# Kernel optimization log

Measured on AMD Instinct MI355X. Metric: run time of the kernel, lower is better.

Reference implementation:

```python
"""Hybrid diffusion / flow-matching backbone over latent tokens with a context prefix.

Inputs:
  x      (BATCH, SEQ, D_MODEL)      noisy latent tokens, flattened grid (row = t // GRID_W, col = t % GRID_W)
  c      (BATCH, D_MODEL)           conditioning vector (timestep + pooled condition)
  ctx    (BATCH, CTX_LEN, D_MODEL)  context tokens (un-noised prefix of the same trunk)
  c_ctx  (D_MODEL,)                 learned constant modulation vector for context tokens
  plus per-layer weights.
Output:
  (BATCH, SEQ, D_MODEL) latent stream after DEPTH layers and a final RMSNorm.

Layer i uses token mixer (i mod 3): 0 = gated GQA with QK-RMSNorm and 2-D axial rotary,
1 = gated 2-D neighbourhood attention with relative position bias, 2 = gated multi-head
latent attention with a decoupled 2-D rotary key. Each layer is one adaLN-modulated,
pre-RMSNorm, gated-residual sub-layer; the mixer branch carries a SiLU gate path.
"""
import jax, jax.numpy as jnp
from jax import lax

D_MODEL = 1024
BATCH = 4
SEQ = 8192
DEPTH = 4

GRID_W = 64
CTX_LEN = 256
N_MIXERS = 3
Q_BLOCK = 128
ROPE_THETA = 10000.0
NORM_EPS = 1e-6

GQA_HEAD_DIM = 128
GQA_HEADS = D_MODEL // GQA_HEAD_DIM
GQA_KV_HEADS = GQA_HEADS // 4
GQA_GROUP = GQA_HEADS // GQA_KV_HEADS
GQA_WIDTH = GQA_HEADS * GQA_HEAD_DIM
GQA_KV_WIDTH = GQA_KV_HEADS * GQA_HEAD_DIM
GQA_PROJ = 2 * GQA_WIDTH + 2 * GQA_KV_WIDTH

NA_HEAD_DIM = 64
NA_HEADS = D_MODEL // NA_HEAD_DIM
NA_WIDTH = NA_HEADS * NA_HEAD_DIM
NA_KH = 8
NA_KW = 16
NA_PROJ = 4 * NA_WIDTH

MLA_HEADS = 8
MLA_Q_LORA = 512
MLA_KV_LORA = 256
MLA_NOPE = 128
MLA_ROPE = 64
MLA_V = 128
MLA_WIDTH = MLA_HEADS * MLA_V
MLA_PROJ = MLA_Q_LORA + MLA_KV_LORA + MLA_ROPE + MLA_WIDTH


def rms_norm(x, g):
    xf = x.astype(jnp.float32)
    y = xf * lax.rsqrt(jnp.mean(xf * xf, axis=-1, keepdims=True) + NORM_EPS)
    return (y * g.astype(jnp.float32)).astype(x.dtype)


def axial_rope_tables(n_tok, rot_dim):
    n_freq = rot_dim // 4
    inv = ROPE_THETA ** (-jnp.arange(n_freq, dtype=jnp.float32) / n_freq)
    t = jnp.arange(n_tok)
    row = (t // GRID_W).astype(jnp.float32)
    col = (t % GRID_W).astype(jnp.float32)
    ang_r = row[:, None] * inv
    ang_c = col[:, None] * inv
    ang = jnp.concatenate([ang_r, ang_r, ang_c, ang_c], axis=-1)
    return jnp.cos(ang), jnp.sin(ang)


def apply_axial_rope(x, cos, sin):
    n_freq = x.shape[-1] // 4
    bshape = (cos.shape[0],) + (1,) * (x.ndim - 3) + (cos.shape[1],)
    xs = x.reshape(x.shape[:-1] + (2, 2, n_freq))
    rot = jnp.concatenate([-xs[..., 1:2, :], xs[..., 0:1, :]], axis=-2).reshape(x.shape)
    return x * cos.reshape(bshape).astype(x.dtype) + rot * sin.reshape(bshape).astype(x.dtype)


def blocked_attention(q, k, v, scale):
    b, n_q = q.shape[:2]
    nb = n_q // Q_BLOCK
    qb = jnp.moveaxis(q.reshape((b, nb, Q_BLOCK) + q.shape[2:]), 1, 0)

    def one_block(q_blk):
        s = jnp.einsum('bqkgd,bnkd->bkgqn', q_blk, k, preferred_element_type=jnp.float32) * scale
        p = jax.nn.softmax(s, axis=-1).astype(v.dtype)
        return jnp.einsum('bkgqn,bnkd->bqkgd', p, v)

    o = lax.map(one_block, qb)
    return jnp.moveaxis(o, 0, 1).reshape((b, n_q) + o.shape[3:])


def gqa_axial_mixer(h_lat, h_ctx, w_in, q_g, k_g, w_out, cos, sin, need_ctx):
    def project(h):
        b, n = h.shape[:2]
        q, k, v, g = jnp.split(h @ w_in, [GQA_WIDTH, GQA_WIDTH + GQA_KV_WIDTH, GQA_WIDTH + 2 * GQA_KV_WIDTH], axis=-1)
        q = rms_norm(q.reshape(b, n, GQA_KV_HEADS, GQA_GROUP, GQA_HEAD_DIM), q_g)
        k = rms_norm(k.reshape(b, n, GQA_KV_HEADS, GQA_HEAD_DIM), k_g)
        v = v.reshape(b, n, GQA_KV_HEADS, GQA_HEAD_DIM)
        return q, k, v, g

    q_l, k_l, v_l, g_l = project(h_lat)
    q_c, k_c, v_c, g_c = project(h_ctx)
    q_l = apply_axial_rope(q_l, cos, sin)
    k_l = apply_axial_rope(k_l, cos, sin)
    scale = GQA_HEAD_DIM ** -0.5
    o_l = blocked_attention(q_l, jnp.concatenate([k_c, k_l], axis=1), jnp.concatenate([v_c, v_l], axis=1), scale)
    y_l = (o_l.reshape(h_lat.shape[:2] + (GQA_WIDTH,)) * jax.nn.silu(g_l)) @ w_out
    if not need_ctx:
        return y_l, None
    o_c = blocked_attention(q_c, k_c, v_c, scale)
    y_c = (o_c.reshape(h_ctx.shape[:2] + (GQA_WIDTH,)) * jax.nn.silu(g_c)) @ w_out
    return y_l, y_c


def neighbourhood_mixer(h_lat, h_ctx, w_in, rpb, w_out, need_ctx):
    b, n = h_lat.shape[:2]
    rows = n // GRID_W
    kh = min(NA_KH, rows)
    kw = NA_KW

    def project(h):
        q, k, v, g = jnp.split(h @ w_in, [NA_WIDTH, 2 * NA_WIDTH, 3 * NA_WIDTH], axis=-1)
        sh = h.shape[:2] + (NA_HEADS, NA_HEAD_DIM)
        return q.reshape(sh), k.reshape(sh), v.reshape(sh), g

    q_l, k_l, v_l, g_l = project(h_lat)
    q_c, k_c, v_c, g_c = project(h_ctx)
    grid = (b, rows, GRID_W, NA_HEADS, NA_HEAD_DIM)
    qg, kg, vg = q_l.reshape(grid), k_l.reshape(grid), v_l.reshape(grid)
    scale = NA_HEAD_DIM ** -0.5
    row_start = jnp.clip(jnp.arange(rows) - kh // 2, 0, rows - kh)
    col_idx = jnp.clip(jnp.arange(GRID_W) - kw // 2, 0, GRID_W - kw)[:, None] + jnp.arange(kw)
    col_off = col_idx - jnp.arange(GRID_W)[:, None] + (NA_KW - 1)

    def row_block(r):
        rs = row_start[r]
        q_r = lax.dynamic_index_in_dim(qg, r, axis=1, keepdims=False)
        k_win = lax.dynamic_slice_in_dim(kg, rs, kh, axis=1)[:, :, col_idx]
        v_win = lax.dynamic_slice_in_dim(vg, rs, kh, axis=1)[:, :, col_idx]
        row_off = rs + jnp.arange(kh) - r + (NA_KH - 1)
        bias = rpb[:, row_off[None, :, None], col_off[:, None, :]]
        s_loc = jnp.einsum('bqhd,biqjhd->bhqij', q_r, k_win, preferred_element_type=jnp.float32) * scale + bias
        s_ctx = jnp.einsum('bqhd,bchd->bhqc', q_r, k_c, preferred_element_type=jnp.float32) * scale
        s = jnp.concatenate([s_loc.reshape(b, NA_HEADS, GRID_W, kh * kw), s_ctx], axis=-1)
        p = jax.nn.softmax(s, axis=-1).astype(v_l.dtype)
        p_loc = p[..., :kh * kw].reshape(b, NA_HEADS, GRID_W, kh, kw)
        p_ctx = p[..., kh * kw:]
        return jnp.einsum('bhqij,biqjhd->bqhd', p_loc, v_win) + jnp.einsum('bhqc,bchd->bqhd', p_ctx, v_c)

    o = lax.map(row_block, jnp.arange(rows))
    o = jnp.moveaxis(o, 0, 1).reshape(b, n, NA_WIDTH)
    y_l = (o * jax.nn.silu(g_l)) @ w_out
    if not need_ctx:
        return y_l, None
    o_c = blocked_attention(q_c[:, :, :, None, :], k_c, v_c, scale)
    y_c = (o_c.reshape(h_ctx.shape[:2] + (NA_WIDTH,)) * jax.nn.silu(g_c)) @ w_out
    return y_l, y_c


def mla_mixer(h_lat, h_ctx, w_in, q_g, kv_g, w_uq, w_ukv, w_out, cos, sin, need_ctx):
    def project(h, use_rope):
        b, n = h.shape[:2]
        c_q, c_kv, k_r, g = jnp.split(h @ w_in, [MLA_Q_LORA, MLA_Q_LORA + MLA_KV_LORA, MLA_Q_LORA + MLA_KV_LORA + MLA_ROPE], axis=-1)
        q = (rms_norm(c_q, q_g) @ w_uq).reshape(b, n, MLA_HEADS, MLA_NOPE + MLA_ROPE)
        kv = (rms_norm(c_kv, kv_g) @ w_ukv).reshape(b, n, MLA_HEADS, MLA_NOPE + MLA_V)
        q_nope, q_rope = q[..., :MLA_NOPE], q[..., MLA_NOPE:]
        k_nope, v = kv[..., :MLA_NOPE], kv[..., MLA_NOPE:]
        k_r = k_r[:, :, None, :]
        if use_rope:
            q_rope = apply_axial_rope(q_rope, cos, sin)
            k_r = apply_axial_rope(k_r, cos, sin)
        q = jnp.concatenate([q_nope, q_rope], axis=-1)
        k = jnp.concatenate([k_nope, jnp.broadcast_to(k_r, (b, n, MLA_HEADS, MLA_ROPE))], axis=-1)
        return q, k, v, g

    q_l, k_l, v_l, g_l = project(h_lat, True)
    q_c, k_c, v_c, g_c = project(h_ctx, False)
    scale = (MLA_NOPE + MLA_ROPE) ** -0.5
    o_l = blocked_attention(q_l[:, :, :, None, :], jnp.concatenate([k_c, k_l], axis=1), jnp.concatenate([v_c, v_l], axis=1), scale)
    y_l = (o_l.reshape(h_lat.shape[:2] + (MLA_WIDTH,)) * jax.nn.silu(g_l)) @ w_out
    if not need_ctx:
        return y_l, None
    o_c = blocked_attention(q_c[:, :, :, None, :], k_c, v_c, scale)
    y_c = (o_c.reshape(h_ctx.shape[:2] + (MLA_WIDTH,)) * jax.nn.silu(g_c)) @ w_out
    return y_l, y_c


def setup_inputs(seed: int = 0) -> dict:
    key = jax.random.key(seed)
    ks = jax.random.split(key, 24)
    f32 = jnp.float32
    D = D_MODEL
    n_a = len(range(0, DEPTH, N_MIXERS))
    n_b = len(range(1, DEPTH, N_MIXERS))
    n_c = len(range(2, DEPTH, N_MIXERS))

    def dense(k, shape):
        return jax.random.normal(k, shape, f32) * shape[-2] ** -0.5

    def gain(k, shape):
        return 1.0 + 0.05 * jax.random.normal(k, shape, f32)

    return {
        'x': jax.random.normal(ks[0], (BATCH, SEQ, D), f32),
        'c': jax.random.normal(ks[1], (BATCH, D), f32),
        'ctx': jax.random.normal(ks[2], (BATCH, CTX_LEN, D), f32),
        'c_ctx': jax.random.normal(ks[3], (D,), f32),
        'mod_w': 0.5 * dense(ks[4], (DEPTH, D, 3 * D)),
        'mod_b': 0.01 * jax.random.normal(ks[5], (DEPTH, 3 * D), f32),
        'norm_g': gain(ks[6], (DEPTH, D)),
        'final_g': gain(ks[7], (D,)),
        'ga_w_in': dense(ks[8], (n_a, D, GQA_PROJ)),
        'ga_q_g': gain(ks[9], (n_a, GQA_HEAD_DIM)),
        'ga_k_g': gain(ks[10], (n_a, GQA_HEAD_DIM)),
        'ga_w_out': dense(ks[11], (n_a, GQA_WIDTH, D)),
        'na_w_in': dense(ks[12], (n_b, D, NA_PROJ)),
        'na_rpb': 0.1 * jax.random.normal(ks[13], (n_b, NA_HEADS, 2 * NA_KH - 1, 2 * NA_KW - 1), f32),
        'na_w_out': dense(ks[14], (n_b, NA_WIDTH, D)),
        'mla_w_in': dense(ks[15], (n_c, D, MLA_PROJ)),
        'mla_q_g': gain(ks[16], (n_c, MLA_Q_LORA)),
        'mla_kv_g': gain(ks[17], (n_c, MLA_KV_LORA)),
        'mla_w_uq': dense(ks[18], (n_c, MLA_Q_LORA, MLA_HEADS * (MLA_NOPE + MLA_ROPE))),
        'mla_w_ukv': dense(ks[19], (n_c, MLA_KV_LORA, MLA_HEADS * (MLA_NOPE + MLA_V))),
        'mla_w_out': dense(ks[20], (n_c, MLA_WIDTH, D)),
    }


def reference(x, c, ctx, c_ctx, mod_w, mod_b, norm_g, final_g,
              ga_w_in, ga_q_g, ga_k_g, ga_w_out,
              na_w_in, na_rpb, na_w_out,
              mla_w_in, mla_q_g, mla_kv_g, mla_w_uq, mla_w_ukv, mla_w_out):
    n_lat = x.shape[1]
    cos_a, sin_a = axial_rope_tables(n_lat, GQA_HEAD_DIM)
    cos_m, sin_m = axial_rope_tables(n_lat, MLA_ROPE)
    xc = ctx
    for i in range(DEPTH):
        kind, j = i % N_MIXERS, i // N_MIXERS
        need_ctx = i < DEPTH - 1
        shift, scale, gate = jnp.split(jax.nn.silu(c) @ mod_w[i] + mod_b[i], 3, axis=-1)
        shift_c, scale_c, gate_c = jnp.split(jax.nn.silu(c_ctx) @ mod_w[i] + mod_b[i], 3, axis=-1)
        h = rms_norm(x, norm_g[i]) * (1.0 + scale[:, None]) + shift[:, None]
        hc = rms_norm(xc, norm_g[i]) * (1.0 + scale_c) + shift_c
        if kind == 0:
            y, yc = gqa_axial_mixer(h, hc, ga_w_in[j], ga_q_g[j], ga_k_g[j], ga_w_out[j], cos_a, sin_a, need_ctx)
        elif kind == 1:
            y, yc = neighbourhood_mixer(h, hc, na_w_in[j], na_rpb[j], na_w_out[j], need_ctx)
        else:
            y, yc = mla_mixer(h, hc, mla_w_in[j], mla_q_g[j], mla_kv_g[j], mla_w_uq[j], mla_w_ukv[j], mla_w_out[j], cos_m, sin_m, need_ctx)
        x = x + gate[:, None] * y
        if need_ctx:
            xc = xc + gate_c * yc
    return rms_norm(x, final_g)
```

## Files before the change

kernel.hip:

```cpp
#include <hip/hip_runtime.h>
#include <hip/hip_cooperative_groups.h>
#include <cstdio>
#include <cstring>
namespace cg = cooperative_groups;

#define LAS __attribute__((address_space(3)))
typedef unsigned short bf16_t;
typedef short bf16x8 __attribute__((ext_vector_type(8)));
typedef short s16x4 __attribute__((ext_vector_type(4)));
typedef float f32x4 __attribute__((ext_vector_type(4)));
typedef float f32x16 __attribute__((ext_vector_type(16)));
typedef unsigned u32x4 __attribute__((ext_vector_type(4)));
typedef unsigned u32x2 __attribute__((ext_vector_type(2)));

constexpr int NB = 4, SEQ = 8192, CTX = 256, DM = 1024, TPB = SEQ + CTX, T = NB * TPB;
constexpr int DEPTH = 4;
constexpr float EPS = 1e-6f;
constexpr int NTHREADS = 512;
constexpr int LDS_BYTES = 131072;

constexpr size_t OFF_XSC = 0;
constexpr size_t OFF_HB = OFF_XSC + (size_t)NB * CTX * DM * 4;
constexpr size_t OFF_PJ = OFF_HB + (size_t)T * DM * 2;
constexpr size_t OFF_QM = OFF_PJ + (size_t)T * 4096 * 2;
constexpr size_t OFF_W = OFF_QM + (size_t)T * 1536 * 2;
constexpr size_t W_GA_IN = 0, W_GA_OUT = W_GA_IN + 2ull * 2560 * 1024, W_NA_IN = W_GA_OUT + 2ull * 1024 * 1024, W_NA_OUT = W_NA_IN + 4096ull * 1024,
                 W_ML_IN = W_NA_OUT + 1024ull * 1024, W_ML_UQ = W_ML_IN + 2048ull * 1024, W_ML_UKV = W_ML_UQ + 1536ull * 512, W_ML_OUT = W_ML_UKV + 2048ull * 256,
                 W_END = W_ML_OUT + 1024ull * 1024;
constexpr size_t OFF_MODP = OFF_W + W_END * 2;
constexpr size_t OFF_MOD = OFF_MODP + 16ull * 4 * 5 * 3072 * 4;
constexpr size_t OFF_TABA = OFF_MOD + 4ull * 5 * 3072 * 4;
constexpr size_t OFF_TABM = OFF_TABA + 128ull * 32 * 8;
constexpr size_t WS_END = OFF_TABM + 128ull * 16 * 8;

struct WDesc { const float* src; unsigned long long dst; int K, N, Npad, tile0; };
struct Op { int type, i0, i1, i2; unsigned long long p0, p1, p2, p3; };
enum { OP_PRE = 0, OP_MODFIN, OP_NORM, OP_GEMM_BF, OP_GEMM_RES, OP_GQA_POST, OP_ATT_GQA, OP_ATT_NA, OP_MLA_POST1, OP_MLA_POST2, OP_ATT_MLA, OP_FINAL, OP_GEMM_BF_NOSYNC };
constexpr int MAXOPS = 40, NWD = 10;
struct Params {
  const float *x, *c, *ctx, *c_ctx, *mod_w, *mod_b, *norm_g, *final_g, *ga_q_g, *ga_k_g, *na_rpb, *mla_q_g, *mla_kv_g;
  float* out; char* ws;
  WDesc wd[NWD];
  int nops, ntiles_w;
  Op ops[MAXOPS];
};

__device__ const float INV_A[32] = {1.000000000e+00f, 7.498942614e-01f, 5.623413324e-01f, 4.216965139e-01f, 3.162277639e-01f, 2.371373773e-01f, 1.778279394e-01f, 1.333521307e-01f, 1.000000015e-01f, 7.498941571e-02f, 5.623413250e-02f, 4.216965288e-02f, 3.162277490e-02f, 2.371373773e-02f, 1.778279431e-02f, 1.333521493e-02f, 9.999999776e-03f, 7.498941850e-03f, 5.623413250e-03f, 4.216964822e-03f, 3.162277630e-03f, 2.371373586e-03f, 1.778279431e-03f, 1.333521446e-03f, 1.000000047e-03f, 7.498942432e-04f, 5.623413017e-04f, 4.216965172e-04f, 3.162277571e-04f, 2.371373703e-04f, 1.778279402e-04f, 1.333521504e-04f};
__device__ const float INV_M[16] = {1.000000000e+00f, 5.623413324e-01f, 3.162277639e-01f, 1.778279394e-01f, 1.000000015e-01f, 5.623413250e-02f, 3.162277490e-02f, 1.778279431e-02f, 9.999999776e-03f, 5.623413250e-03f, 3.162277630e-03f, 1.778279431e-03f, 1.000000047e-03f, 5.623413017e-04f, 3.162277571e-04f, 1.778279402e-04f};

__device__ __forceinline__ float bf2f(short b) { return __uint_as_float(((unsigned)(unsigned short)b) << 16); }
__device__ __forceinline__ unsigned cvtpk(float lo, float hi) { unsigned r; asm volatile("v_cvt_pk_bf16_f32 %0, %1, %2" : "=v"(r) : "v"(lo), "v"(hi)); return r; }
__device__ __forceinline__ bf16x8 pack8(const float* v) { u32x4 w = {cvtpk(v[0], v[1]), cvtpk(v[2], v[3]), cvtpk(v[4], v[5]), cvtpk(v[6], v[7])}; return *reinterpret_cast<bf16x8*>(&w); }
__device__ __forceinline__ float silu_f(float g) { return g * __builtin_amdgcn_rcpf(1.f + __builtin_amdgcn_exp2f(-g * 1.4426950408889634f)); }
__device__ __forceinline__ float wave_sum(float v) {
#pragma unroll
  for (int o = 32; o >= 1; o >>= 1) v += __shfl_xor(v, o);
  return v;
}
__device__ __forceinline__ const float* res_src(const Params& p, int layer, int row) {
  const int b = row / TPB, j = row - b * TPB;
  if (j < CTX) return (layer == 0 ? p.ctx : (const float*)(p.ws + OFF_XSC)) + ((size_t)b * CTX + j) * DM;
  return (layer == 0 ? p.x : (const float*)p.out) + ((size_t)b * SEQ + (j - CTX)) * DM;
}
__device__ __forceinline__ float* res_dst(const Params& p, int row) {
  const int b = row / TPB, j = row - b * TPB;
  if (j < CTX) return (float*)(p.ws + OFF_XSC) + ((size_t)b * CTX + j) * DM;
  return p.out + ((size_t)b * SEQ + (j - CTX)) * DM;
}

namespace pg8 {
constexpr int BM = 256, BK = 64, HALF = 128, HTB = HALF * BK * 2, STAGE_BYTES = 8 * HTB, NXCD = 8, WGM = 8;
__device__ __forceinline__ int lds_byte(int r, int c) { const int st = (r >> 4) * 2 + (c >> 5), rr = r & 15, cc = c & 31, ob = rr * 64 + cc * 2; return st * 1024 + (ob ^ (((ob >> 9) & 1) << 5)); }
__device__ __forceinline__ void stage_rc(int b, int& R, int& C) { const int st = b / 1024, sb = b % 1024, swz = sb ^ (((sb >> 9) & 1) << 5); R = (st >> 1) * 16 + swz / 64; C = (st & 1) * 32 + (swz % 64) / 2; }
__device__ __forceinline__ int perm32(int rho) { const int n = rho >> 4, i = rho & 15; return 8 * (i >> 2) + 4 * n + (i & 3); }
struct Unit { int pm, pn; };
struct Gemm { const bf16_t* A; const bf16_t* Bt; int M, N, K, lda; };
struct StaticOrder {
  int nM, nN, nwg, G, c;
  __device__ void init(int M, int N, int G_, int c_) { nM = M / BM; nN = N / BM; nwg = nM * nN; G = G_; c = c_; }
  __device__ bool next(int i, Unit& u) const {
    const long L = (long)i * G + c; if (L >= nwg) return false;
    int wgid = (int)L; { const int q = nwg / NXCD, r = nwg % NXCD, xcd = wgid % NXCD, off = wgid / NXCD; wgid = (xcd < r ? xcd * (q + 1) : r * (q + 1) + (xcd - r) * q) + off; }
    const int nig = WGM * nN, gid = wgid / nig, fm = gid * WGM, gsz = (nM - fm) < WGM ? (nM - fm) : WGM;
    u.pm = fm + ((wgid % nig) % gsz); u.pn = (wgid % nig) / gsz; return true;
  }
};
struct EpiBf16 {
  static constexpr bool PERM = true;
  bf16_t* O; int ldc;
  __device__ __forceinline__ void operator()(const f32x4 (&acc)[2][2][4][2], const Unit& u, int wr, int wc, int fr, int fq) const {
    const int row0 = u.pm * BM + wr * 64 + fr, col0 = u.pn * BM + wc * 32 + 8 * fq;
#pragma unroll
    for (int ai = 0; ai < 2; ++ai)
#pragma unroll
      for (int m = 0; m < 4; ++m) { bf16_t* rowp = O + (size_t)(row0 + ai * HALF + m * 16) * ldc + col0;
#pragma unroll
        for (int bj = 0; bj < 2; ++bj) { const f32x4 v0 = acc[ai][bj][m][0], v1 = acc[ai][bj][m][1];
          u32x4 w; w.x = cvtpk(v0[0], v0[1]); w.y = cvtpk(v0[2], v0[3]); w.z = cvtpk(v1[0], v1[1]); w.w = cvtpk(v1[2], v1[3]);
          *(u32x4*)(rowp + bj * HALF) = w; } }
  }
};
struct EpiResid {
  static constexpr bool PERM = false;
  const float* res_lat; const float* res_ctx; float* out_lat; float* out_ctx; const float* mod;
  __device__ __forceinline__ void operator()(const f32x4 (&acc)[2][2][4][2], const Unit& u, int wr, int wc, int fr, int fq) const {
    const int b = u.pm / 33, lt = u.pm - b * 33;
    const float* rb; float* ob; const float* g;
    if (lt == 0) { rb = res_ctx + (size_t)b * CTX * DM; ob = out_ctx + (size_t)b * CTX * DM; g = mod + 4 * 3072 + 2048; }
    else { const size_t o = ((size_t)b * SEQ + (size_t)(lt - 1) * 256) * DM; rb = res_lat + o; ob = out_lat + o; g = mod + b * 3072 + 2048; }
    const int lr0 = wr * 64 + fr, col0 = u.pn * BM + wc * 32 + 4 * fq;
    f32x4 gv[2][2];
#pragma unroll
    for (int bj = 0; bj < 2; ++bj)
#pragma unroll
      for (int n = 0; n < 2; ++n) gv[bj][n] = *(const f32x4*)(g + col0 + bj * HALF + n * 16);
#pragma unroll
    for (int ai = 0; ai < 2; ++ai)
#pragma unroll
      for (int m = 0; m < 4; ++m) { const size_t ro = (size_t)(lr0 + ai * HALF + m * 16) * DM + col0;
#pragma unroll
        for (int bj = 0; bj < 2; ++bj)
#pragma unroll
          for (int n = 0; n < 2; ++n) { const f32x4 r = *(const f32x4*)(rb + ro + bj * HALF + n * 16);
            *(f32x4*)(ob + ro + bj * HALF + n * 16) = r + gv[bj][n] * acc[ai][bj][m][n]; } }
  }
};

template <class Epi>
__device__ __forceinline__ void gemm_phase(LAS unsigned char* lds, const Gemm g, const StaticOrder& S, const Epi& E, const int tid) {
  const int wid = __builtin_amdgcn_readfirstlane(tid >> 6), lane = tid & 63, wr = wid >> 2, wc = wid & 3, fr = lane & 15, fq = lane >> 4;
  const int K = g.K, nt = K / BK, lda = g.lda;
  unsigned voffA[2], voffB[2];
#pragma unroll
  for (int i = 0; i < 2; ++i) { int R, C; stage_rc(tid * 16 + i * 8192, R, C); const int Rb = Epi::PERM ? ((R & ~31) + perm32(R & 31)) : R;
    voffA[i] = (unsigned)(R * lda + C) * 2u; voffB[i] = (unsigned)(Rb * K + C) * 2u; }
  const size_t kstep = (size_t)(BK * 2);
  const size_t hstepA = (size_t)HALF * lda * 2, hstepB = (size_t)HALF * K * 2;
  const size_t tstepA = 2 * hstepA, tstepB = 2 * hstepB;
  const unsigned ldsw = (unsigned)wid * 1024u;
  const int aoff = lds_byte(wr * 64 + fr, fq * 8), boff = lds_byte(wc * 32 + fr, fq * 8);
#define PG8_SA(b, h) (((b) * 2 + (h)) * HTB)
#define PG8_SB(b, h) ((4 + (b) * 2 + (h)) * HTB)
#define PG8_STAGE(bufoff, gbase, voff) do { _Pragma("unroll") for (int _i = 0; _i < 2; ++_i) \
    __builtin_amdgcn_global_load_lds((const unsigned*)((const char*)(gbase) + (voff)[_i]), (LAS unsigned*)(lds + (bufoff) + ldsw + _i * 8192), 16, 0, 0); } while (0)
#define PG8_LDA(dst, b, h) do { _Pragma("unroll") for (int m = 0; m < 4; ++m) _Pragma("unroll") for (int k = 0; k < 2; ++k) dst[m][k] = *(const LAS bf16x8*)(lds + PG8_SA(b, h) + aoff + m * 2048 + k * 1024); } while (0)
#define PG8_LDB(dst, b, h) do { _Pragma("unroll") for (int n = 0; n < 2; ++n) _Pragma("unroll") for (int k = 0; k < 2; ++k) dst[n][k] = *(const LAS bf16x8*)(lds + PG8_SB(b, h) + boff + n * 2048 + k * 1024); } while (0)
#define PG8_MMA(ai, bj, At, Bt) do { __builtin_amdgcn_s_setprio(1); _Pragma("unroll") for (int m = 0; m < 4; ++m) _Pragma("unroll") for (int n = 0; n < 2; ++n) _Pragma("unroll") for (int k = 0; k < 2; ++k) \
    acc[ai][bj][m][n] = __builtin_amdgcn_mfma_f32_16x16x32_bf16(Bt[n][k], At[m][k], acc[ai][bj][m][n], 0, 0, 0); __builtin_amdgcn_s_setprio(0); } while (0)
#define PG8_WAIT_V(n) asm volatile("s_waitcnt vmcnt(" #n ")" ::: "memory")
#define PG8_WAIT_L(n) asm volatile("s_waitcnt lgkmcnt(" #n ")" ::: "memory")
#define PG8_BAR __builtin_amdgcn_s_barrier()
#define PG8_SCHED __builtin_amdgcn_sched_barrier(0)
  Unit cur, nxt; int ui = 0;
  if (!S.next(0, cur)) return;
  f32x4 acc[2][2][4][2];
#pragma unroll
  for (int a = 0; a < 2; ++a)
#pragma unroll
    for (int b = 0; b < 2; ++b)
#pragma unroll
      for (int m = 0; m < 4; ++m)
#pragma unroll
        for (int n = 0; n < 2; ++n) acc[a][b][m][n] = (f32x4){0.f, 0.f, 0.f, 0.f};
  bf16x8 At[4][2], B0[2][2], B1[2][2];
  const char* cA = (const char*)g.A + (size_t)cur.pm * tstepA; const char* cB = (const char*)g.Bt + (size_t)cur.pn * tstepB;
  PG8_STAGE(PG8_SB(0, 0), cB, voffB); PG8_STAGE(PG8_SA(0, 0), cA, voffA); PG8_STAGE(PG8_SB(0, 1), cB + hstepB, voffB); PG8_STAGE(PG8_SA(0, 1), cA + hstepA, voffA);
  if (wr == 1) PG8_BAR;
  PG8_WAIT_V(4); PG8_BAR;
  PG8_STAGE(PG8_SB(1, 0), cB + kstep, voffB); PG8_STAGE(PG8_SA(1, 0), cA + kstep, voffA); PG8_STAGE(PG8_SB(1, 1), cB + hstepB + kstep, voffB);
  PG8_WAIT_V(6); PG8_BAR;
  for (;;) {
    const bool has_next = S.next(ui + 1, nxt);
    const char* nA = has_next ? (const char*)g.A + (size_t)nxt.pm * tstepA : cA; const char* nB = has_next ? (const char*)g.Bt + (size_t)nxt.pn * tstepB : cB;
    for (int t = 0; t < nt; t += 2) {
      const bool last = (t == nt - 2);
      const char* a1 = cA + (size_t)(t + 1) * kstep;
      const char* a2 = last ? nA : cA + (size_t)(t + 2) * kstep; const char* b2 = last ? nB : cB + (size_t)(t + 2) * kstep;
      const char* a3 = a2 + kstep; const char* b3 = b2 + kstep;
      PG8_LDB(B0, 0, 0); PG8_SCHED; PG8_LDA(At, 0, 0); PG8_STAGE(PG8_SA(1, 1), a1 + hstepA, voffA);
      PG8_WAIT_L(8); PG8_BAR; PG8_WAIT_L(0); PG8_MMA(0, 0, At, B0); PG8_BAR; PG8_SCHED;
      PG8_LDB(B1, 0, 1); PG8_STAGE(PG8_SB(0, 0), b2, voffB);
      PG8_BAR; PG8_WAIT_L(0); PG8_MMA(0, 1, At, B1); PG8_BAR;
      PG8_LDA(At, 0, 1); PG8_STAGE(PG8_SA(0, 0), a2, voffA);
      PG8_BAR; PG8_WAIT_L(0); PG8_MMA(1, 0, At, B0); PG8_BAR; PG8_SCHED;
      PG8_STAGE(PG8_SB(0, 1), b2 + hstepB, voffB);
      PG8_WAIT_V(6); PG8_BAR; PG8_MMA(1, 1, At, B1); PG8_BAR;
      PG8_LDB(B0, 1, 0); PG8_SCHED; PG8_LDA(At, 1, 0); PG8_STAGE(PG8_SA(0, 1), a2 + hstepA, voffA);
      PG8_WAIT_L(8); PG8_BAR; PG8_WAIT_L(0); PG8_MMA(0, 0, At, B0); PG8_BAR; PG8_SCHED;
      PG8_LDB(B1, 1, 1); PG8_STAGE(PG8_SB(1, 0), b3, voffB);
      PG8_BAR; PG8_WAIT_L(0); PG8_MMA(0, 1, At, B1); PG8_BAR;
      PG8_LDA(At, 1, 1); PG8_STAGE(PG8_SA(1, 0), a3, voffA);
      PG8_BAR; PG8_WAIT_L(0); PG8_MMA(1, 0, At, B0); PG8_BAR; PG8_SCHED;
      PG8_STAGE(PG8_SB(1, 1), b3 + hstepB, voffB);
      PG8_WAIT_V(6); PG8_BAR; PG8_MMA(1, 1, At, B1); PG8_BAR;
    }
    E(acc, cur, wr, wc, fr, fq);
    if (!has_next) break;
#pragma unroll
    for (int a = 0; a < 2; ++a)
#pragma unroll
      for (int b = 0; b < 2; ++b)
#pragma unroll
        for (int m = 0; m < 4; ++m)
#pragma unroll
          for (int n = 0; n < 2; ++n) acc[a][b][m][n] = (f32x4){0.f, 0.f, 0.f, 0.f};
    cur = nxt; cA = nA; cB = nB; ++ui;
  }
  PG8_WAIT_V(0);
  if (wr == 0) PG8_BAR;
  PG8_BAR;
#undef PG8_SA
#undef PG8_SB
#undef PG8_STAGE
#undef PG8_LDA
#undef PG8_LDB
#undef PG8_MMA
#undef PG8_WAIT_V
#undef PG8_WAIT_L
#undef PG8_BAR
#undef PG8_SCHED
}
}

#define SBAR() __builtin_amdgcn_sched_barrier(0)
__device__ __forceinline__ int crow(int r, int hi) { return (r & 3) + 8 * (r >> 2) + 4 * hi; }
constexpr float THR = 8.f;
template <int DQK> struct ScaleOf;
template <> struct ScaleOf<64> { static constexpr float v = 0.125f; };
template <> struct ScaleOf<128> { static constexpr float v = 0.088388347648318440f; };
template <> struct ScaleOf<192> { static constexpr float v = 0.072168783648703220f; };

template <int DQK>
__device__ __forceinline__ void partialSM(f32x16& p0, f32x16& p1, float& m_reg, float& mn, float& alpha) {
  constexpr float SCALE = ScaleOf<DQK>::v, C = SCALE * 1.4426950408889634f;
  float pmax = p0[0];
#pragma unroll
  for (int r = 1; r < 16; ++r) pmax = fmaxf(pmax, p0[r]);
#pragma unroll
  for (int r = 0; r < 16; ++r) pmax = fmaxf(pmax, p1[r]);
  { auto rr = __builtin_amdgcn_permlane32_swap(__float_as_uint(pmax), __float_as_uint(pmax), false, false);
    pmax = fmaxf(__uint_as_float(rr[0]), __uint_as_float(rr[1])); }
  if (__builtin_expect(__all(pmax - m_reg <= THR / SCALE), 1)) { mn = m_reg; alpha = 1.f; }
  else { mn = fmaxf(m_reg, pmax); alpha = __builtin_amdgcn_exp2f((m_reg - mn) * C); m_reg = mn; }
  const float mnC = -mn * C;
#pragma unroll
  for (int r = 0; r < 16; ++r) p0[r] = fmaf(p0[r], C, mnC);
#pragma unroll
  for (int r = 0; r < 16; ++r) p1[r] = fmaf(p1[r], C, mnC);
#pragma unroll
  for (int r = 0; r < 16; ++r) p0[r] = __builtin_amdgcn_exp2f(p0[r]);
}
__device__ __forceinline__ void finishSM(f32x16& p0, f32x16& p1, float alpha, float& l_reg, bf16x8& pa0, bf16x8& pa1, bf16x8& pa2, bf16x8& pa3) {
#pragma unroll
  for (int r = 0; r < 16; ++r) p1[r] = __builtin_amdgcn_exp2f(p1[r]);
  float ps = 0;
#pragma unroll
  for (int r = 0; r < 16; ++r) ps += p0[r];
#pragma unroll
  for (int r = 0; r < 16; ++r) ps += p1[r];
  { auto rr = __builtin_amdgcn_permlane32_swap(__float_as_uint(ps), __float_as_uint(ps), false, false);
    ps = __uint_as_float(rr[0]) + __uint_as_float(rr[1]); }
  l_reg = l_reg * alpha + ps;
#define PK4(P, BASE, OUT) do { unsigned a0 = cvtpk(P[BASE + 0], P[BASE + 1]), a1 = cvtpk(P[BASE + 2], P[BASE + 3]);   \
    unsigned b0 = cvtpk(P[BASE + 4], P[BASE + 5]), b1 = cvtpk(P[BASE + 6], P[BASE + 7]);                              \
    auto r0 = __builtin_amdgcn_permlane32_swap(a0, b0, false, false); auto r1 = __builtin_amdgcn_permlane32_swap(a1, b1, false, false); \
    u32x4 w = {r0[0], r1[0], r0[1], r1[1]}; OUT = *reinterpret_cast<bf16x8*>(&w); } while (0)
  PK4(p0, 0, pa0); PK4(p0, 8, pa1); PK4(p1, 0, pa2); PK4(p1, 8, pa3);
#undef PK4
}
template <int DQK>
__device__ __forceinline__ void qkt(f32x16& p0, f32x16& p1, const char* Ks, const bf16x8* qr, int r32, int hi) {
  constexpr int RB = DQK * 2;
  p0 = f32x16{}; p1 = f32x16{};
#pragma unroll
  for (int d0 = 0; d0 < DQK / 16; ++d0) { const int cb = (d0 * 16 + hi * 8) * 2;
    bf16x8 b0 = *reinterpret_cast<const bf16x8*>(Ks + r32 * RB + (cb ^ ((r32 & 7) << 4)));
    bf16x8 b1 = *reinterpret_cast<const bf16x8*>(Ks + (32 + r32) * RB + (cb ^ ((r32 & 7) << 4)));
    p0 = __builtin_amdgcn_mfma_f32_32x32x16_bf16(b0, qr[d0], p0, 0, 0, 0);
    p1 = __builtin_amdgcn_mfma_f32_32x32x16_bf16(b1, qr[d0], p1, 0, 0, 0); }
}
template <int NCB> __device__ __forceinline__ int v_st(int k, int c) { const int kk = (k & ~0xC) | ((k & 4) << 1) | ((k & 8) >> 1); return ((kk >> 3) * NCB + (c >> 5)) * 512 + ((kk & 7) * 32 + (c & 31)) * 2; }
__device__ __forceinline__ int v_rd_base(int lane) { return ((lane & 3) << 3) | (((lane >> 2) & 3) << 6) | (((lane >> 4) & 1) << 5) | (((lane >> 5) & 1) << 8); }
template <int OFF> __device__ __forceinline__ s16x4 tr_read(int vb) {
  s16x4 r; asm volatile("ds_read_b64_tr_b16 %0, %1 offset:%2" : "=&v"(r) : "v"(vb), "i"(OFF) : "memory"); return r;
}
template <int NCB, int D0> __device__ __forceinline__ void pv_one(f32x16& od, int vb, bf16x8 pa0, bf16x8 pa1, bf16x8 pa2, bf16x8 pa3) {
#define VOFF(ks, half) (D0 * 512 + (ks) * (NCB * 1024) + (half) * (NCB * 512))
  const s16x4 l0 = tr_read<VOFF(0, 0)>(vb), h0 = tr_read<VOFF(0, 1)>(vb), l1 = tr_read<VOFF(1, 0)>(vb), h1 = tr_read<VOFF(1, 1)>(vb);
  const s16x4 l2 = tr_read<VOFF(2, 0)>(vb), h2 = tr_read<VOFF(2, 1)>(vb), l3 = tr_read<VOFF(3, 0)>(vb), h3 = tr_read<VOFF(3, 1)>(vb);
#undef VOFF
  asm volatile("s_waitcnt lgkmcnt(0)" ::: "memory"); SBAR();
#define PK(L, H) (bf16x8){L[0], L[1], L[2], L[3], H[0], H[1], H[2], H[3]}
  od = __builtin_amdgcn_mfma_f32_32x32x16_bf16(pa0, PK(l0, h0), od, 0, 0, 0);
  od = __builtin_amdgcn_mfma_f32_32x32x16_bf16(pa1, PK(l1, h1), od, 0, 0, 0);
  od = __builtin_amdgcn_mfma_f32_32x32x16_bf16(pa2, PK(l2, h2), od, 0, 0, 0);
  od = __builtin_amdgcn_mfma_f32_32x32x16_bf16(pa3, PK(l3, h3), od, 0, 0, 0);
#undef PK
}
template <int NCB> __device__ __forceinline__ void pv_all(f32x16* o, int vb, bf16x8 pa0, bf16x8 pa1, bf16x8 pa2, bf16x8 pa3) {
  pv_one<NCB, 0>(o[0], vb, pa0, pa1, pa2, pa3); pv_one<NCB, 1>(o[1], vb, pa0, pa1, pa2, pa3);
  if constexpr (NCB == 4) { pv_one<NCB, 2>(o[2], vb, pa0, pa1, pa2, pa3); pv_one<NCB, 3>(o[3], vb, pa0, pa1, pa2, pa3); }
}

template <int DQK, int DV, int MODE, int SD>
__device__ __forceinline__ void attn_body(const bf16_t* __restrict__ Qb, int ldq, const bf16_t* __restrict__ Kp, const bf16_t* __restrict__ K2p, const bf16_t* __restrict__ Vp, int ldk,
                                          int krow_base, bf16_t* __restrict__ OG, int ldo, int NT, int na_r0, char* lds, int tid) {
  constexpr int NQ = DQK / 16, NCB = DV / 32, SHM_K = 64 * DQK * 2, SHM_V = 64 * DV * 2, RB = DQK * 2;
  constexpr int NKC = DQK / 64, NVC = DV / 64;
  constexpr float SCALE = ScaleOf<DQK>::v;
  const int wid = tid >> 6, lane = tid & 63, r32 = lane & 31, hi = lane >> 5;
  constexpr int SE = 0, SO = SD - 1;
  char* V_lds = lds; char* K_lds = lds + 2 * SHM_V;
  float* wsl = (float*)(lds + 2 * SHM_V + 2 * SHM_K) + wid * 64; float* li_l = wsl; float* al_l = wsl + 32;
  const float* bias_l = (const float*)(lds + 2 * SHM_V + 2 * SHM_K + 8 * 64 * 4);
  float m_reg = -1e30f, l_reg = 0; f32x16 o[NCB]; bf16x8 qr[NQ];
#pragma unroll
  for (int d = 0; d < NCB; ++d) o[d] = f32x16{};
  const bf16_t* Qw = Qb + (size_t)(wid * 32 + r32) * ldq + hi * 8;
#pragma unroll
  for (int d0 = 0; d0 < NQ; ++d0) qr[d0] = *reinterpret_cast<const bf16x8*>(Qw + d0 * 16);
  const int sr = tid >> 4, sc = (tid & 15) * 8, sr8 = tid >> 3, sc8 = (tid & 7) * 8;
  const int vb0 = (int)(uintptr_t)V_lds + v_rd_base(lane);
  struct { bf16x8 k[NKC], v[NVC]; } sr_[SD];
  auto tile_row = [&](int j) -> int {
    if constexpr (MODE == 0) return krow_base + j * 64;
    else { if (j < 4) return krow_base + j * 64; int kr = na_r0 - 8 + j; kr = kr < 0 ? 0 : (kr > 127 ? 127 : kr); return krow_base + CTX + kr * 64; }
  };
#define SLOAD(i, j) do { const size_t kr_ = (size_t)tile_row(j);                                                                              \
    if constexpr (DQK >= 128) { sr_[i].k[0] = *reinterpret_cast<const bf16x8*>(Kp + (kr_ + sr) * ldk + sc); sr_[i].k[1] = *reinterpret_cast<const bf16x8*>(Kp + (kr_ + 32 + sr) * ldk + sc); } \
    if constexpr (DQK == 192) sr_[i].k[2] = *reinterpret_cast<const bf16x8*>(K2p + (kr_ + sr8) * ldk + sc8);                                 \
    if constexpr (DQK == 64) sr_[i].k[0] = *reinterpret_cast<const bf16x8*>(Kp + (kr_ + sr8) * ldk + sc8);                                   \
    if constexpr (DV == 128) { sr_[i].v[0] = *reinterpret_cast<const bf16x8*>(Vp + (kr_ + sr) * ldk + sc); sr_[i].v[1] = *reinterpret_cast<const bf16x8*>(Vp + (kr_ + 32 + sr) * ldk + sc); } \
    else sr_[i].v[0] = *reinterpret_cast<const bf16x8*>(Vp + (kr_ + sr8) * ldk + sc8); } while (0)
#define KSW(row, colB) ((row) * RB + ((colB) ^ (((row) & 7) << 4)))
#define SWRITE(b, i) do {                                                                                                                       \
    if constexpr (DV == 128) { *(bf16x8*)(V_lds + (b) * SHM_V + v_st<NCB>(sr, sc)) = sr_[i].v[0]; *(bf16x8*)(V_lds + (b) * SHM_V + v_st<NCB>(32 + sr, sc)) = sr_[i].v[1]; } \
    else *(bf16x8*)(V_lds + (b) * SHM_V + v_st<NCB>(sr8, sc8)) = sr_[i].v[0];                                                                  \
    if constexpr (DQK >= 128) { *(bf16x8*)(K_lds + (b) * SHM_K + KSW(sr, sc * 2)) = sr_[i].k[0]; *(bf16x8*)(K_lds + (b) * SHM_K + KSW(32 + sr, sc * 2)) = sr_[i].k[1]; } \
    if constexpr (DQK == 192) *(bf16x8*)(K_lds + (b) * SHM_K + KSW(sr8, 256 + sc8 * 2)) = sr_[i].k[2];                                        \
    if constexpr (DQK == 64) *(bf16x8*)(K_lds + (b) * SHM_K + KSW(sr8, sc8 * 2)) = sr_[i].k[0]; } while (0)
#define SWAIT() asm volatile("s_waitcnt vmcnt(%0)" :: "n"(SD == 2 ? NKC + NVC : 0) : "memory")
#define RESC(a) do { if (__any((a) < 1.f)) { if (hi == 0) al_l[r32] = (a); asm volatile("s_waitcnt lgkmcnt(0)" ::: "memory"); \
    _Pragma("unroll") for (int d = 0; d < NCB; ++d) _Pragma("unroll") for (int r = 0; r < 16; ++r) o[d][r] *= al_l[crow(r, hi)]; } } while (0)
  auto na_mask = [&](f32x16& p0, f32x16& p1, int j) {
    if constexpr (MODE == 1) {
      if (j >= 4) {
        const int krraw = na_r0 - 8 + j, r = na_r0 + (wid >> 1);
        int rs = r - 4; rs = rs < 0 ? 0 : (rs > 120 ? 120 : rs);
        const float NINF = -__builtin_inff();
        if (krraw < rs || krraw >= rs + 8) {
#pragma unroll
          for (int q = 0; q < 16; ++q) { p0[q] = NINF; p1[q] = NINF; }
        } else {
          const float* brow = bias_l + (krraw - r + 7) * 32;
          const int c = (wid & 1) * 32 + r32; int cs = c - 8; cs = cs < 0 ? 0 : (cs > 48 ? 48 : cs);
#pragma unroll
          for (int q = 0; q < 16; ++q) {
            const int k0 = crow(q, hi), k1 = 32 + k0;
            int i0 = k0 - c + 15, i1 = k1 - c + 15; i0 = i0 < 0 ? 0 : (i0 > 30 ? 30 : i0); i1 = i1 < 0 ? 0 : (i1 > 30 ? 30 : i1);
            const float b0 = brow[i0], b1 = brow[i1];
            p0[q] = (k0 >= cs && k0 < cs + 16) ? p0[q] + b0 : NINF;
            p1[q] = (k1 >= cs && k1 < cs + 16) ? p1[q] + b1 : NINF;
          }
        }
      }
    }
  };
  f32x16 pA0, pA1, pB0, pB1; float mnA, mnB, alA, alB; bf16x8 pa0, pa1, pa2, pa3;
  SLOAD(SE, 0); asm volatile("s_waitcnt vmcnt(0)" ::: "memory"); SWRITE(0, SE); __syncthreads();
  qkt<DQK>(pA0, pA1, K_lds, qr, r32, hi); na_mask(pA0, pA1, 0); partialSM<DQK>(pA0, pA1, m_reg, mnA, alA);
  SLOAD(SO, 1); if constexpr (SD == 2) { if (2 < NT) SLOAD(SE, 2); }
  SWAIT(); SWRITE(1, SO); __syncthreads();
  for (int j = 1; j + 1 < NT; j += 2) {
    SBAR(); qkt<DQK>(pB0, pB1, K_lds + SHM_K, qr, r32, hi);
    finishSM(pA0, pA1, alA, l_reg, pa0, pa1, pa2, pa3); SBAR();
    SLOAD(SO, j + SD); SBAR();
    pv_all<NCB>(o, vb0, pa0, pa1, pa2, pa3); na_mask(pB0, pB1, j); partialSM<DQK>(pB0, pB1, m_reg, mnB, alB);
    __syncthreads(); SWAIT(); SWRITE(0, SE);
    RESC(alB); __syncthreads();
    SBAR(); qkt<DQK>(pA0, pA1, K_lds, qr, r32, hi);
    finishSM(pB0, pB1, alB, l_reg, pa0, pa1, pa2, pa3); SBAR();
    if (SD == 1 || j + 3 < NT) SLOAD(SE, j + 1 + SD); SBAR();
    pv_all<NCB>(o, vb0 + SHM_V, pa0, pa1, pa2, pa3); na_mask(pA0, pA1, j + 1); partialSM<DQK>(pA0, pA1, m_reg, mnA, alA);
    __syncthreads(); SWAIT(); SWRITE(1, SO);
    RESC(alA); __syncthreads();
  }
  SBAR(); qkt<DQK>(pB0, pB1, K_lds + SHM_K, qr, r32, hi);
  finishSM(pA0, pA1, alA, l_reg, pa0, pa1, pa2, pa3); SBAR();
  pv_all<NCB>(o, vb0, pa0, pa1, pa2, pa3); na_mask(pB0, pB1, NT - 1); partialSM<DQK>(pB0, pB1, m_reg, mnB, alB);
  __syncthreads(); RESC(alB);
  finishSM(pB0, pB1, alB, l_reg, pa0, pa1, pa2, pa3); SBAR();
  pv_all<NCB>(o, vb0 + SHM_V, pa0, pa1, pa2, pa3);
  if (hi == 0) li_l[r32] = l_reg; asm volatile("s_waitcnt lgkmcnt(0)" ::: "memory");
  float rli[16];
#pragma unroll
  for (int r = 0; r < 16; ++r) rli[r] = __builtin_amdgcn_rcpf(li_l[crow(r, hi)]);
  bf16_t* Ow = OG + (size_t)(wid * 32) * ldo;
#pragma unroll
  for (int r = 0; r < 16; ++r) { const int orow = crow(r, hi);
#pragma unroll
    for (int d0 = 0; d0 < NCB; ++d0) { bf16_t* pp = Ow + (size_t)orow * ldo + d0 * 32 + r32;
      const float g = bf2f((short)*pp); const float v = o[d0][r] * rli[r] * silu_f(g);
      *pp = (bf16_t)(cvtpk(v, v) & 0xffffu); } }
#undef SLOAD
#undef SWRITE
#undef SWAIT
#undef RESC
#undef KSW
}

template <int DQK, int DV>
__device__ __forceinline__ void attn_body_seq(const bf16_t* __restrict__ Qb, int ldq, const bf16_t* __restrict__ Kp, const bf16_t* __restrict__ K2p, const bf16_t* __restrict__ Vp, int ldk,
                                              int krow_base, bf16_t* __restrict__ OG, int ldo, int NT, char* lds, int tid) {
  constexpr int NQ = DQK / 16, NCB = DV / 32, SHM_K = 64 * DQK * 2, SHM_V = 64 * DV * 2, RB = DQK * 2;
  constexpr int NKC = DQK / 64, NVC = DV / 64;
  const int wid = tid >> 6, lane = tid & 63, r32 = lane & 31, hi = lane >> 5;
  char* V_lds = lds; char* K_lds = lds + 2 * SHM_V;
  float* wsl = (float*)(lds + 2 * SHM_V + 2 * SHM_K) + wid * 64; float* li_l = wsl; float* al_l = wsl + 32;
  float m_reg = -1e30f, l_reg = 0; f32x16 o[NCB]; bf16x8 qr[NQ];
#pragma unroll
  for (int d = 0; d < NCB; ++d) o[d] = f32x16{};
  const bf16_t* Qw = Qb + (size_t)(wid * 32 + r32) * ldq + hi * 8;
#pragma unroll
  for (int d0 = 0; d0 < NQ; ++d0) qr[d0] = *reinterpret_cast<const bf16x8*>(Qw + d0 * 16);
  const int sr = tid >> 4, sc = (tid & 15) * 8, sr8 = tid >> 3, sc8 = (tid & 7) * 8;
  const int vb0 = (int)(uintptr_t)V_lds + v_rd_base(lane);
  bf16x8 sk[NKC], sv[NVC];
#define SLOAD(j) do { const size_t kr_ = (size_t)(krow_base + (j) * 64);                                                                      \
    if constexpr (DQK >= 128) { sk[0] = *reinterpret_cast<const bf16x8*>(Kp + (kr_ + sr) * ldk + sc); sk[1] = *reinterpret_cast<const bf16x8*>(Kp + (kr_ + 32 + sr) * ldk + sc); } \
    if constexpr (DQK == 192) sk[2] = *reinterpret_cast<const bf16x8*>(K2p + (kr_ + sr8) * ldk + sc8);                                       \
    if constexpr (DQK == 64) sk[0] = *reinterpret_cast<const bf16x8*>(Kp + (kr_ + sr8) * ldk + sc8);                                         \
    if constexpr (DV == 128) { sv[0] = *reinterpret_cast<const bf16x8*>(Vp + (kr_ + sr) * ldk + sc); sv[1] = *reinterpret_cast<const bf16x8*>(Vp + (kr_ + 32 + sr) * ldk + sc); } \
    else sv[0] = *reinterpret_cast<const bf16x8*>(Vp + (kr_ + sr8) * ldk + sc8); } while (0)
#define KSW(row, colB) ((row) * RB + ((colB) ^ (((row) & 7) << 4)))
#define SWRITE(b) do {                                                                                                                          \
    if constexpr (DV == 128) { *(bf16x8*)(V_lds + (b) * SHM_V + v_st<NCB>(sr, sc)) = sv[0]; *(bf16x8*)(V_lds + (b) * SHM_V + v_st<NCB>(32 + sr, sc)) = sv[1]; } \
    else *(bf16x8*)(V_lds + (b) * SHM_V + v_st<NCB>(sr8, sc8)) = sv[0];                                                                        \
    if constexpr (DQK >= 128) { *(bf16x8*)(K_lds + (b) * SHM_K + KSW(sr, sc * 2)) = sk[0]; *(bf16x8*)(K_lds + (b) * SHM_K + KSW(32 + sr, sc * 2)) = sk[1]; } \
    if constexpr (DQK == 192) *(bf16x8*)(K_lds + (b) * SHM_K + KSW(sr8, 256 + sc8 * 2)) = sk[2];                                              \
    if constexpr (DQK == 64) *(bf16x8*)(K_lds + (b) * SHM_K + KSW(sr8, sc8 * 2)) = sk[0]; } while (0)
  SLOAD(0); asm volatile("s_waitcnt vmcnt(0)" ::: "memory"); SWRITE(0); __syncthreads();
  for (int j = 0; j < NT; ++j) {
    const int bsel = j & 1;
    if (j + 1 < NT) SLOAD(j + 1);
    SBAR();
    f32x16 p0, p1; float mn, al; bf16x8 pa0, pa1, pa2, pa3;
    qkt<DQK>(p0, p1, K_lds + bsel * SHM_K, qr, r32, hi);
    partialSM<DQK>(p0, p1, m_reg, mn, al);
    finishSM(p0, p1, al, l_reg, pa0, pa1, pa2, pa3);
    if (__any(al < 1.f)) { if (hi == 0) al_l[r32] = al; asm volatile("s_waitcnt lgkmcnt(0)" ::: "memory");
#pragma unroll
      for (int d = 0; d < NCB; ++d)
#pragma unroll
        for (int r = 0; r < 16; ++r) o[d][r] *= al_l[crow(r, hi)]; }
    SBAR();
    pv_all<NCB>(o, vb0 + bsel * SHM_V, pa0, pa1, pa2, pa3);
    if (j + 1 < NT) SWRITE(bsel ^ 1);
    __syncthreads();
  }
  if (hi == 0) li_l[r32] = l_reg; asm volatile("s_waitcnt lgkmcnt(0)" ::: "memory");
  float rli[16];
#pragma unroll
  for (int r = 0; r < 16; ++r) rli[r] = __builtin_amdgcn_rcpf(li_l[crow(r, hi)]);
  bf16_t* Ow = OG + (size_t)(wid * 32) * ldo;
#pragma unroll
  for (int r = 0; r < 16; ++r) { const int orow = crow(r, hi);
#pragma unroll
    for (int d0 = 0; d0 < NCB; ++d0) { bf16_t* pp = Ow + (size_t)orow * ldo + d0 * 32 + r32;
      const float g = bf2f((short)*pp); const float v = o[d0][r] * rli[r] * silu_f(g);
      *pp = (bf16_t)(cvtpk(v, v) & 0xffffu); } }
#undef SLOAD
#undef SWRITE
#undef KSW
}

__device__ __forceinline__ void phase_pre(const Params& p, char* lds, const int tid) {
  float* tl = (float*)lds;
  for (int tt = blockIdx.x; tt < p.ntiles_w; tt += gridDim.x) {
    int di = 0;
#pragma unroll
    for (int i = 1; i < NWD; ++i) if (tt >= p.wd[i].tile0) di = i;
    const float* src = p.wd[di].src; bf16_t* dst = (bf16_t*)(p.ws + OFF_W) + p.wd[di].dst; const int K = p.wd[di].K, N = p.wd[di].N, local = tt - p.wd[di].tile0;
    const int nkt = K >> 6, kt = local % nkt, ntile = local / nkt;
    const int kk = tid >> 3, n8 = (tid & 7) * 8;
    f32x4 a = {0.f, 0.f, 0.f, 0.f}, b = a;
    if (ntile * 64 < N) { const float* sp = src + (size_t)(kt * 64 + kk) * N + ntile * 64 + n8; a = *(const f32x4*)sp; b = *(const f32x4*)(sp + 4); }
    __syncthreads();
#pragma unroll
    for (int i = 0; i < 4; ++i) { tl[(n8 + i) * 65 + kk] = a[i]; tl[(n8 + 4 + i) * 65 + kk] = b[i]; }
    __syncthreads();
    const int n = tid >> 3, k8 = (tid & 7) * 8; float v[8];
#pragma unroll
    for (int i = 0; i < 8; ++i) v[i] = tl[n * 65 + k8 + i];
    *(bf16x8*)(dst + (size_t)(ntile * 64 + n) * K + kt * 64 + k8) = pack8(v);
  }
  float* part = (float*)(p.ws + OFF_MODP);
  for (int it = blockIdx.x; it < 4 * 16 * 6; it += gridDim.x) {
    const int nb = it % 6, kc = (it / 6) & 15, layer = it / 96;
    __syncthreads();
    if (tid < 320) { const int s = tid >> 6, kk = tid & 63; const float cv = s < 4 ? p.c[s * DM + kc * 64 + kk] : p.c_ctx[kc * 64 + kk]; tl[tid] = silu_f(cv); }
    __syncthreads();
    const int n = nb * 512 + tid; const float* wp = p.mod_w + ((size_t)layer * DM + kc * 64) * 3072 + n;
    float a0 = 0, a1 = 0, a2 = 0, a3 = 0, a4 = 0;
#pragma unroll 8
    for (int kk = 0; kk < 64; ++kk) { const float w = wp[(size_t)kk * 3072]; a0 += tl[kk] * w; a1 += tl[64 + kk] * w; a2 += tl[128 + kk] * w; a3 += tl[192 + kk] * w; a4 += tl[256 + kk] * w; }
    float* pp = part + ((size_t)(kc * 4 + layer) * 5) * 3072 + n;
    pp[0] = a0; pp[3072] = a1; pp[2 * 3072] = a2; pp[3 * 3072] = a3; pp[4 * 3072] = a4;
  }
  for (int i = blockIdx.x * NTHREADS + tid; i < 128 * 48; i += gridDim.x * NTHREADS) {
    int pos, f; float inv; float2* dstp;
    if (i < 128 * 32) { pos = i >> 5; f = i & 31; inv = INV_A[f]; dstp = (float2*)(p.ws + OFF_TABA) + i; }
    else { const int q = i - 128 * 32; pos = q >> 4; f = q & 15; inv = INV_M[f]; dstp = (float2*)(p.ws + OFF_TABM) + q; }
    const float angf = (float)pos * inv;
    const double ang = (double)angf, k = __builtin_rint(ang * 0.15915494309189535), r = ang - k * 6.283185307179586476925287, r2 = r * r;
    double sn = r, cs = 1.0, ts = r, tc = 1.0;
#pragma unroll 1
    for (int q = 1; q <= 14; ++q) { tc = -tc * r2 / (double)((2 * q - 1) * (2 * q)); cs += tc; ts = -ts * r2 / (double)((2 * q) * (2 * q + 1)); sn += ts; }
    *dstp = make_float2((float)cs, (float)sn);
  }
}
__device__ __forceinline__ void phase_modfin(const Params& p, const int tid) {
  const float* part = (const float*)(p.ws + OFF_MODP); float* mod = (float*)(p.ws + OFF_MOD);
  for (int i = blockIdx.x * NTHREADS + tid; i < 4 * 5 * 3072; i += gridDim.x * NTHREADS) {
    const int n = i % 3072, layer = i / (5 * 3072);
    float a = p.mod_b[layer * 3072 + n];
#pragma unroll
    for (int kc = 0; kc < 16; ++kc) a += part[(size_t)kc * (4 * 5 * 3072) + i];
    mod[i] = a;
  }
}
__device__ __forceinline__ void phase_norm(const Params& p, int layer, const int tid) {
  const int lane = tid & 63, gw = blockIdx.x * 8 + (tid >> 6), nw = gridDim.x * 8;
  const float* mod = (const float*)(p.ws + OFF_MOD) + (size_t)layer * 5 * 3072; const float* g = p.norm_g + layer * DM; bf16_t* hb = (bf16_t*)(p.ws + OFF_HB);
  for (int row = gw; row < T; row += nw) {
    const float* xr = res_src(p, layer, row);
    const int b = row / TPB, j = row - b * TPB; const float* m = mod + (j < CTX ? 4 : b) * 3072;
    f32x4 v[4]; float ss = 0;
#pragma unroll
    for (int i = 0; i < 4; ++i) { v[i] = *(const f32x4*)(xr + i * 256 + lane * 4); ss += v[i][0] * v[i][0] + v[i][1] * v[i][1] + v[i][2] * v[i][2] + v[i][3] * v[i][3]; }
    ss = wave_sum(ss); const float rstd = rsqrtf(ss * (1.f / DM) + EPS);
#pragma unroll
    for (int i = 0; i < 4; ++i) { const int col = i * 256 + lane * 4; const f32x4 gg = *(const f32x4*)(g + col), sh = *(const f32x4*)(m + col), scl = *(const f32x4*)(m + 1024 + col);
      float y[4];
#pragma unroll
      for (int e = 0; e < 4; ++e) y[e] = v[i][e] * rstd * gg[e] * (1.f + scl[e]) + sh[e];
      u32x2 w = {cvtpk(y[0], y[1]), cvtpk(y[2], y[3])}; *(u32x2*)(hb + (size_t)row * DM + col) = w; }
  }
}
__device__ __forceinline__ void phase_final(const Params& p, const int tid) {
  const int lane = tid & 63, gw = blockIdx.x * 8 + (tid >> 6), nw = gridDim.x * 8;
  for (int row = gw; row < NB * SEQ; row += nw) {
    float* xr = p.out + (size_t)row * DM; f32x4 v[4]; float ss = 0;
#pragma unroll
    for (int i = 0; i < 4; ++i) { v[i] = *(const f32x4*)(xr + i * 256 + lane * 4); ss += v[i][0] * v[i][0] + v[i][1] * v[i][1] + v[i][2] * v[i][2] + v[i][3] * v[i][3]; }
    ss = wave_sum(ss); const float rstd = rsqrtf(ss * (1.f / DM) + EPS);
#pragma unroll
    for (int i = 0; i < 4; ++i) { const int col = i * 256 + lane * 4; const f32x4 gg = *(const f32x4*)(p.final_g + col); *(f32x4*)(xr + col) = v[i] * rstd * gg; }
  }
}
__device__ __forceinline__ void phase_gqa_post(const Params& p, int j, const int tid) {
  const int lane = tid & 63, gw = blockIdx.x * 8 + (tid >> 6), nw = gridDim.x * 8, g4 = lane >> 4, i = lane & 15;
  bf16_t* pj = (bf16_t*)(p.ws + OFF_PJ); const float2* tab = (const float2*)(p.ws + OFF_TABA);
  const float* qg = p.ga_q_g + j * 128; const float* kg = p.ga_k_g + j * 128;
  for (int wi = gw; wi < T * 10 / 4; wi += nw) {
    const int hv = wi * 4 + g4, row = hv / 10, h = hv - row * 10;
    bf16_t* ptr = pj + (size_t)row * 2560 + h * 128 + i * 8;
    const bf16x8 raw = *(const bf16x8*)ptr; float x[8]; float ss = 0;
#pragma unroll
    for (int e = 0; e < 8; ++e) { x[e] = bf2f(raw[e]); ss += x[e] * x[e]; }
    ss += __shfl_xor(ss, 1); ss += __shfl_xor(ss, 2); ss += __shfl_xor(ss, 4); ss += __shfl_xor(ss, 8);
    const float rstd = rsqrtf(ss * (1.f / 128.f) + EPS); const float* gn = (h < 8 ? qg : kg) + i * 8;
#pragma unroll
    for (int e = 0; e < 8; ++e) x[e] = x[e] * rstd * gn[e];
    const int b = row / TPB, jj = row - b * TPB; const bool lat = jj >= CTX; const int t = jj - CTX;
    const int axis = i >> 3, half = (i >> 2) & 1, pos = lat ? (axis ? (t & 63) : (t >> 6)) : 0;
    float y[8];
#pragma unroll
    for (int e = 0; e < 8; ++e) { const float xp = __shfl_xor(x[e], 4); const float2 cs = tab[pos * 32 + (i & 3) * 8 + e];
      y[e] = lat ? (half ? x[e] * cs.x + xp * cs.y : x[e] * cs.x - xp * cs.y) : x[e]; }
    *(bf16x8*)ptr = pack8(y);
  }
}
__device__ __forceinline__ void phase_mla_post1(const Params& p, const int tid) {
  const int lane = tid & 63, gw = blockIdx.x * 8 + (tid >> 6), nw = gridDim.x * 8;
  bf16_t* pj = (bf16_t*)(p.ws + OFF_PJ); const float2* tab = (const float2*)(p.ws + OFF_TABM);
  for (int row = gw; row < T; row += nw) {
    bf16_t* pr = pj + (size_t)row * 2048;
    { const bf16x8 raw = *(const bf16x8*)(pr + lane * 8); float x[8]; float ss = 0;
#pragma unroll
      for (int e = 0; e < 8; ++e) { x[e] = bf2f(raw[e]); ss += x[e] * x[e]; }
      ss = wave_sum(ss); const float rstd = rsqrtf(ss * (1.f / 512.f) + EPS);
#pragma unroll
      for (int e = 0; e < 8; ++e) x[e] = x[e] * rstd * p.mla_q_g[lane * 8 + e];
      *(bf16x8*)(pr + lane * 8) = pack8(x); }
    { const int l2 = lane & 31; const bf16x8 raw = *(const bf16x8*)(pr + 512 + l2 * 8); float x[8]; float ss = 0;
#pragma unroll
      for (int e = 0; e < 8; ++e) { x[e] = bf2f(raw[e]); ss += x[e] * x[e]; }
      ss = wave_sum(ss) * 0.5f; const float rstd = rsqrtf(ss * (1.f / 256.f) + EPS);
#pragma unroll
      for (int e = 0; e < 8; ++e) x[e] = x[e] * rstd * p.mla_kv_g[l2 * 8 + e];
      if (lane < 32) *(bf16x8*)(pr + 512 + l2 * 8) = pack8(x); }
    { const int b = row / TPB, jj = row - b * TPB; const bool lat = jj >= CTX; const int t = jj - CTX;
      const int l3 = lane & 7; const bf16x8 raw = *(const bf16x8*)(pr + 768 + l3 * 8);
      const int axis = l3 >> 2, half = (l3 >> 1) & 1, pos = lat ? (axis ? (t & 63) : (t >> 6)) : 0; float y[8];
#pragma unroll
      for (int e = 0; e < 8; ++e) { const float x = bf2f(raw[e]); const float xp = __shfl_xor(x, 2); const float2 cs = tab[pos * 16 + (l3 & 1) * 8 + e];
        y[e] = half ? x * cs.x + xp * cs.y : x * cs.x - xp * cs.y; }
      if (lat && lane < 8) *(bf16x8*)(pr + 768 + l3 * 8) = pack8(y); }
  }
}
__device__ __forceinline__ void phase_mla_post2(const Params& p, const int tid) {
  const int lane = tid & 63, gw = blockIdx.x * 8 + (tid >> 6), nw = gridDim.x * 8, h = lane >> 3, i = lane & 7;
  bf16_t* qm = (bf16_t*)(p.ws + OFF_QM); const float2* tab = (const float2*)(p.ws + OFF_TABM);
  for (int lr = gw; lr < NB * SEQ; lr += nw) {
    const int b = lr >> 13, t = lr & 8191; const size_t row = (size_t)b * TPB + CTX + t;
    bf16_t* ptr = qm + row * 1536 + h * 192 + 128 + i * 8; const bf16x8 raw = *(const bf16x8*)ptr;
    const int axis = i >> 2, half = (i >> 1) & 1, pos = axis ? (t & 63) : (t >> 6); float y[8];
#pragma unroll
    for (int e = 0; e < 8; ++e) { const float x = bf2f(raw[e]); const float xp = __shfl_xor(x, 2); const float2 cs = tab[pos * 16 + (i & 1) * 8 + e];
      y[e] = half ? x * cs.x + xp * cs.y : x * cs.x - xp * cs.y; }
    *(bf16x8*)ptr = pack8(y);
  }
}
__device__ __forceinline__ void phase_att_gqa(const Params& p, int need_ctx, char* lds, const int tid) {
  bf16_t* pj = (bf16_t*)(p.ws + OFF_PJ);
  const int nit = 1024 + (need_ctx ? 32 : 0);
  for (int it = blockIdx.x; it < nit; it += gridDim.x) {
    int b, h, row0, nt;
    if (it < 1024) { b = it >> 8; h = (it >> 5) & 7; row0 = b * TPB + CTX + (it & 31) * 256; nt = TPB / 64; }
    else { const int q = it - 1024; b = q >> 3; h = q & 7; row0 = b * TPB; nt = CTX / 64; }
    __syncthreads();
    attn_body<128, 128, 0, 2>(pj + (size_t)row0 * 2560 + h * 128, 2560, pj + 1024 + (h >> 2) * 128, nullptr, pj + 1280 + (h >> 2) * 128, 2560, b * TPB,
                           pj + (size_t)row0 * 2560 + 1536 + h * 128, 2560, nt, 0, lds, tid);
  }
}
__device__ __forceinline__ void phase_att_mla(const Params& p, int need_ctx, char* lds, const int tid) {
  bf16_t* pj = (bf16_t*)(p.ws + OFF_PJ); bf16_t* kvm = pj + (size_t)T * 2048; bf16_t* qm = (bf16_t*)(p.ws + OFF_QM);
  const int nit = 1024 + (need_ctx ? 32 : 0);
  for (int it = blockIdx.x; it < nit; it += gridDim.x) {
    int b, h, row0, nt;
    if (it < 1024) { b = it >> 8; h = (it >> 5) & 7; row0 = b * TPB + CTX + (it & 31) * 256; nt = TPB / 64; }
    else { const int q = it - 1024; b = q >> 3; h = q & 7; row0 = b * TPB; nt = CTX / 64; }
    __syncthreads();
    attn_body_seq<192, 128>(qm + (size_t)row0 * 1536 + h * 192, 1536, kvm + h * 256, pj + 768, kvm + h * 256 + 128, 2048, b * TPB,
                            pj + (size_t)row0 * 2048 + 832 + h * 128, 2048, nt, lds, tid);
  }
}
__device__ __forceinline__ void phase_att_na(const Params& p, int need_ctx, char* lds, const int tid) {
  bf16_t* pj = (bf16_t*)(p.ws + OFF_PJ);
  float* bias_l = (float*)(lds + 2 * 8192 + 2 * 8192 + 8 * 64 * 4);
  const int nit = 2048 + (need_ctx ? 64 : 0);
  for (int it = blockIdx.x; it < nit; it += gridDim.x) {
    __syncthreads();
    if (it < 2048) {
      const int b = it >> 9, h = (it >> 5) & 15, r0 = (it & 31) * 4, row0 = b * TPB + CTX + r0 * 64;
      if (tid < 15 * 32) { const int ro = tid >> 5, co = tid & 31; bias_l[tid] = co < 31 ? p.na_rpb[(h * 15 + ro) * 31 + co] * 8.f : 0.f; }
      attn_body<64, 64, 1, 2>(pj + (size_t)row0 * 4096 + h * 64, 4096, pj + 1024 + h * 64, nullptr, pj + 2048 + h * 64, 4096, b * TPB,
                           pj + (size_t)row0 * 4096 + 3072 + h * 64, 4096, 16, r0, lds, tid);
    } else {
      const int q = it - 2048, b = q >> 4, h = q & 15, row0 = b * TPB;
      attn_body<64, 64, 0, 2>(pj + (size_t)row0 * 4096 + h * 64, 4096, pj + 1024 + h * 64, nullptr, pj + 2048 + h * 64, 4096, b * TPB,
                           pj + (size_t)row0 * 4096 + 3072 + h * 64, 4096, 4, 0, lds, tid);
    }
  }
}

__global__ void __launch_bounds__(NTHREADS, 2) fwd_megakernel(const Params p) {
  extern __shared__ __attribute__((aligned(16))) unsigned char shm[];
  cg::grid_group grid = cg::this_grid();
  char* lds = (char*)shm;
  for (int oi = 0; oi < p.nops; ++oi) {
    const Op op = p.ops[oi];
    int tid = threadIdx.x; asm volatile("" : "+v"(tid));
#ifndef PHM
#define PHM 0xffff
#endif
#define PH(k) if constexpr (((PHM) >> (k)) & 1)
    switch (op.type) {
      case OP_PRE: PH(0) phase_pre(p, lds, tid); break;
      case OP_MODFIN: PH(1) phase_modfin(p, tid); break;
      case OP_NORM: PH(2) phase_norm(p, op.i0, tid); break;
      case OP_GEMM_BF: case OP_GEMM_BF_NOSYNC: PH(3) {
        pg8::Gemm g{(const bf16_t*)op.p0, (const bf16_t*)op.p1, T, op.i0, op.i1, op.i2};
        pg8::StaticOrder S; S.init(T, op.i0, (int)gridDim.x, (int)blockIdx.x);
        pg8::EpiBf16 E{(bf16_t*)op.p2, op.i0};
        pg8::gemm_phase<pg8::EpiBf16>((LAS unsigned char*)shm, g, S, E, tid);
      } break;
      case OP_GEMM_RES: PH(4) {
        pg8::Gemm g{(const bf16_t*)op.p0, (const bf16_t*)op.p1, T, DM, DM, op.i2};
        pg8::StaticOrder S; S.init(T, DM, (int)gridDim.x, (int)blockIdx.x);
        float* xsc = (float*)(p.ws + OFF_XSC);
        pg8::EpiResid E{op.i0 == 0 ? p.x : (const float*)p.out, op.i0 == 0 ? p.ctx : (const float*)xsc, p.out, xsc, (const float*)(p.ws + OFF_MOD) + (size_t)op.i0 * 5 * 3072};
        pg8::gemm_phase<pg8::EpiResid>((LAS unsigned char*)shm, g, S, E, tid);
      } break;
      case OP_GQA_POST: PH(5) phase_gqa_post(p, op.i0, tid); break;
      case OP_ATT_GQA: PH(6) phase_att_gqa(p, op.i0, lds, tid); break;
      case OP_ATT_NA: PH(7) phase_att_na(p, op.i0, lds, tid); break;
      case OP_MLA_POST1: PH(8) phase_mla_post1(p, tid); break;
      case OP_MLA_POST2: PH(9) phase_mla_post2(p, tid); break;
      case OP_ATT_MLA: PH(10) phase_att_mla(p, op.i0, lds, tid); break;
      case OP_FINAL: PH(11) phase_final(p, tid); break;
      default: break;
    }
    if (op.type != OP_GEMM_BF_NOSYNC) grid.sync(); else __syncthreads();
  }
}

extern "C" void kernel_launch(void* const* d_in, const int* in_sizes, int n_in, void* d_out, int out_size, void* d_ws, size_t ws_size, hipStream_t stream) {
  static int grid_blocks = 0;
  if (!grid_blocks) {
    if (ws_size < WS_END) { fprintf(stderr, "kernel_launch: workspace too small: %zu < %zu\n", ws_size, (size_t)WS_END); return; }
    if (hipFuncSetAttribute((const void*)fwd_megakernel, hipFuncAttributeMaxDynamicSharedMemorySize, LDS_BYTES) != hipSuccess) { fprintf(stderr, "kernel_launch: hipFuncSetAttribute failed\n"); return; }
    int dev = 0, cus = 0, per_cu = 0;
    hipGetDevice(&dev);
    hipDeviceGetAttribute(&cus, hipDeviceAttributeMultiprocessorCount, dev);
    hipOccupancyMaxActiveBlocksPerMultiprocessor(&per_cu, fwd_megakernel, NTHREADS, LDS_BYTES);
    if (per_cu < 1) { fprintf(stderr, "kernel_launch: occupancy query returned %d\n", per_cu); return; }
    grid_blocks = cus;
  }
  Params p; memset(&p, 0, sizeof(p));
  const float* const* in = (const float* const*)d_in;
  p.x = in[0]; p.c = in[1]; p.ctx = in[2]; p.c_ctx = in[3]; p.mod_w = in[4]; p.mod_b = in[5]; p.norm_g = in[6]; p.final_g = in[7];
  const float* ga_w_in = in[8]; p.ga_q_g = in[9]; p.ga_k_g = in[10]; const float* ga_w_out = in[11];
  const float* na_w_in = in[12]; p.na_rpb = in[13]; const float* na_w_out = in[14];
  const float* mla_w_in = in[15]; p.mla_q_g = in[16]; p.mla_kv_g = in[17]; const float* mla_w_uq = in[18]; const float* mla_w_ukv = in[19]; const float* mla_w_out = in[20];
  p.out = (float*)d_out; p.ws = (char*)d_ws;
  int nt = 0, wi = 0;
  auto addw = [&](const float* src, size_t dst, int K, int N, int Npad) { WDesc& w = p.wd[wi++]; w.src = src; w.dst = dst; w.K = K; w.N = N; w.Npad = Npad; w.tile0 = nt; nt += (K / 64) * (Npad / 64); };
  addw(ga_w_in, W_GA_IN, 1024, 2560, 2560); addw(ga_w_in + 1024ull * 2560, W_GA_IN + 2560ull * 1024, 1024, 2560, 2560);
  addw(ga_w_out, W_GA_OUT, 1024, 1024, 1024); addw(ga_w_out + 1024ull * 1024, W_GA_OUT + 1024ull * 1024, 1024, 1024, 1024);
  addw(na_w_in, W_NA_IN, 1024, 4096, 4096); addw(na_w_out, W_NA_OUT, 1024, 1024, 1024);
  addw(mla_w_in, W_ML_IN, 1024, 1856, 2048); addw(mla_w_uq, W_ML_UQ, 512, 1536, 1536); addw(mla_w_ukv, W_ML_UKV, 256, 2048, 2048); addw(mla_w_out, W_ML_OUT, 1024, 1024, 1024);
  p.ntiles_w = nt;
  char* ws = (char*)d_ws; bf16_t* W = (bf16_t*)(ws + OFF_W); bf16_t* hb = (bf16_t*)(ws + OFF_HB); bf16_t* pj = (bf16_t*)(ws + OFF_PJ); bf16_t* qm = (bf16_t*)(ws + OFF_QM);
  int no = 0;
  auto add = [&](int type, int i0, int i1, int i2, const void* p0, const void* p1, const void* p2) { Op& o = p.ops[no++]; o.type = type; o.i0 = i0; o.i1 = i1; o.i2 = i2;
    o.p0 = (unsigned long long)(uintptr_t)p0; o.p1 = (unsigned long long)(uintptr_t)p1; o.p2 = (unsigned long long)(uintptr_t)p2; o.p3 = 0; };
  add(OP_PRE, 0, 0, 0, nullptr, nullptr, nullptr);
  add(OP_MODFIN, 0, 0, 0, nullptr, nullptr, nullptr);
  for (int i = 0; i < DEPTH; ++i) {
    const int kind = i % 3, j = i / 3, need_ctx = i < DEPTH - 1;
    add(OP_NORM, i, 0, 0, nullptr, nullptr, nullptr);
    if (kind == 0) {
      add(OP_GEMM_BF, 2560, 1024, 1024, hb, W + W_GA_IN + (size_t)j * 2560 * 1024, pj);
      add(OP_GQA_POST, j, 0, 0, nullptr, nullptr, nullptr);
      add(OP_ATT_GQA, need_ctx, 0, 0, nullptr, nullptr, nullptr);
      add(OP_GEMM_RES, i, 0, 2560, pj + 1536, W + W_GA_OUT + (size_t)j * 1024 * 1024, nullptr);
    } else if (kind == 1) {
      add(OP_GEMM_BF, 4096, 1024, 1024, hb, W + W_NA_IN, pj);
      add(OP_ATT_NA, need_ctx, 0, 0, nullptr, nullptr, nullptr);
      add(OP_GEMM_RES, i, 0, 4096, pj + 3072, W + W_NA_OUT, nullptr);
    } else {
      add(OP_GEMM_BF, 2048, 1024, 1024, hb, W + W_ML_IN, pj);
      add(OP_MLA_POST1, 0, 0, 0, nullptr, nullptr, nullptr);
      add(OP_GEMM_BF_NOSYNC, 1536, 512, 2048, pj, W + W_ML_UQ, qm);
      add(OP_GEMM_BF, 2048, 256, 2048, pj + 512, W + W_ML_UKV, pj + (size_t)T * 2048);
      add(OP_MLA_POST2, 0, 0, 0, nullptr, nullptr, nullptr);
      add(OP_ATT_MLA, need_ctx, 0, 0, nullptr, nullptr, nullptr);
      add(OP_GEMM_RES, i, 0, 2048, pj + 832, W + W_ML_OUT, nullptr);
    }
  }
  add(OP_FINAL, 0, 0, 0, nullptr, nullptr, nullptr);
  p.nops = no;
  void* args[] = {&p};
  hipError_t e = hipLaunchCooperativeKernel((const void*)fwd_megakernel, dim3(grid_blocks), dim3(NTHREADS), args, LDS_BYTES, stream);
  if (e != hipSuccess) fprintf(stderr, "kernel_launch: cooperative launch failed: %s (grid %d)\n", hipGetErrorString(e), grid_blocks);
}
```

Before: 7.513 ms.

## Replace grid.sync with hierarchical per-XCD barrier and move op program to device constants

```diff
diff --git a/kernel.hip b/kernel.hip
--- a/kernel.hip
+++ b/kernel.hip
@@ -31,19 +31,77 @@
 constexpr size_t OFF_MOD = OFF_MODP + 16ull * 4 * 5 * 3072 * 4;
 constexpr size_t OFF_TABA = OFF_MOD + 4ull * 5 * 3072 * 4;
 constexpr size_t OFF_TABM = OFF_TABA + 128ull * 32 * 8;
-constexpr size_t WS_END = OFF_TABM + 128ull * 16 * 8;
-
-struct WDesc { const float* src; unsigned long long dst; int K, N, Npad, tile0; };
-struct Op { int type, i0, i1, i2; unsigned long long p0, p1, p2, p3; };
+constexpr size_t OFF_BAR = OFF_TABM + 128ull * 16 * 8;
+constexpr size_t WS_END = OFF_BAR + 3456ull * 4;
+
+struct Op { int type, i0, i1, i2; unsigned long long a, b, o; };
 enum { OP_PRE = 0, OP_MODFIN, OP_NORM, OP_GEMM_BF, OP_GEMM_RES, OP_GQA_POST, OP_ATT_GQA, OP_ATT_NA, OP_MLA_POST1, OP_MLA_POST2, OP_ATT_MLA, OP_FINAL, OP_GEMM_BF_NOSYNC };
-constexpr int MAXOPS = 40, NWD = 10;
-struct Params {
-  const float *x, *c, *ctx, *c_ctx, *mod_w, *mod_b, *norm_g, *final_g, *ga_q_g, *ga_k_g, *na_rpb, *mla_q_g, *mla_kv_g;
-  float* out; char* ws;
-  WDesc wd[NWD];
-  int nops, ntiles_w;
-  Op ops[MAXOPS];
-};
+enum { IN_X = 0, IN_C, IN_CTX, IN_CCTX, IN_MODW, IN_MODB, IN_NORMG, IN_FINALG, IN_GA_WIN, IN_GA_QG, IN_GA_KG, IN_GA_WOUT, IN_NA_WIN, IN_NA_RPB, IN_NA_WOUT,
+       IN_ML_WIN, IN_ML_QG, IN_ML_KVG, IN_ML_WUQ, IN_ML_WUKV, IN_ML_WOUT, N_IN };
+struct Params { const float* in[N_IN]; float* out; char* ws; };
+#define KAS __attribute__((address_space(4)))
+typedef const KAS Params* KP;
+
+#ifndef PROBE_DUP
+#define PROBE_DUP 0
+#endif
+constexpr int MAXOPS = 64;
+struct Prog { Op ops[MAXOPS]; int n; };
+constexpr void prog_add1(Prog& P, int type, int i0, int i1, int i2, size_t a, size_t b, size_t o) { Op& q = P.ops[P.n++]; q.type = type; q.i0 = i0; q.i1 = i1; q.i2 = i2; q.a = a; q.b = b; q.o = o; }
+constexpr void prog_add(Prog& P, int type, int i0, int i1, int i2, size_t a, size_t b, size_t o) {
+  const bool gemm = type == OP_GEMM_BF || type == OP_GEMM_BF_NOSYNC;
+  if ((PROBE_DUP & 1) && gemm) prog_add1(P, OP_GEMM_BF, i0, i1, i2, a, b, o);
+  if ((PROBE_DUP & 2) && type == OP_ATT_GQA) prog_add1(P, type, i0, 1, i2, a, b, o);
+  if ((PROBE_DUP & 4) && type == OP_ATT_MLA) prog_add1(P, type, i0, 1, i2, a, b, o);
+  if ((PROBE_DUP & 8) && type == OP_ATT_NA) prog_add1(P, type, i0, 1, i2, a, b, o);
+  if ((PROBE_DUP & 16) && type == OP_NORM) prog_add1(P, type, i0, i1, i2, a, b, o);
+  prog_add1(P, type, i0, i1, i2, a, b, o);
+}
+constexpr Prog make_prog() {
+  Prog P{}; P.n = 0;
+  const size_t W = OFF_W, hb = OFF_HB, pj = OFF_PJ, qm = OFF_QM;
+  prog_add(P, OP_PRE, 0, 0, 0, 0, 0, 0);
+  prog_add(P, OP_MODFIN, 0, 0, 0, 0, 0, 0);
+  for (int i = 0; i < DEPTH; ++i) {
+    const int kind = i % 3, j = i / 3, need_ctx = i < DEPTH - 1;
+    prog_add(P, OP_NORM, i, 0, 0, 0, 0, 0);
+    if (kind == 0) {
+      prog_add(P, OP_GEMM_BF, 2560, 1024, 1024, hb, W + 2 * (W_GA_IN + (size_t)j * 2560 * 1024), pj);
+      prog_add(P, OP_GQA_POST, j, 0, 0, 0, 0, 0);
+      prog_add(P, OP_ATT_GQA, need_ctx, 0, 0, 0, 0, 0);
+      prog_add(P, OP_GEMM_RES, i, 0, 2560, pj + 2 * 1536, W + 2 * (W_GA_OUT + (size_t)j * 1024 * 1024), 0);
+    } else if (kind == 1) {
+      prog_add(P, OP_GEMM_BF, 4096, 1024, 1024, hb, W + 2 * W_NA_IN, pj);
+      prog_add(P, OP_ATT_NA, need_ctx, 0, 0, 0, 0, 0);
+      prog_add(P, OP_GEMM_RES, i, 0, 4096, pj + 2 * 3072, W + 2 * W_NA_OUT, 0);
+    } else {
+      prog_add(P, OP_GEMM_BF, 2048, 1024, 1024, hb, W + 2 * W_ML_IN, pj);
+      prog_add(P, OP_MLA_POST1, 0, 0, 0, 0, 0, 0);
+      prog_add(P, OP_GEMM_BF_NOSYNC, 1536, 512, 2048, pj, W + 2 * W_ML_UQ, qm);
+      prog_add(P, OP_GEMM_BF, 2048, 256, 2048, pj + 2 * 512, W + 2 * W_ML_UKV, pj + (size_t)T * 2048 * 2);
+      prog_add(P, OP_MLA_POST2, 0, 0, 0, 0, 0, 0);
+      prog_add(P, OP_ATT_MLA, need_ctx, 0, 0, 0, 0, 0);
+      prog_add(P, OP_GEMM_RES, i, 0, 2048, pj + 2 * 832, W + 2 * W_ML_OUT, 0);
+    }
+  }
+  prog_add(P, OP_FINAL, 0, 0, 0, 0, 0, 0);
+  return P;
+}
+__device__ const Prog PROG = make_prog();
+
+struct WDesc { int in_idx; int K, N, Npad, tile0; unsigned src_off, dst_off; int pad_; };
+constexpr int NWD = 10;
+struct WTab { WDesc d[NWD]; int ntiles; };
+constexpr WTab make_wtab() {
+  WTab t{}; int nt = 0, wi = 0;
+  auto addw = [&](int in_idx, size_t src_off, size_t dst, int K, int N, int Npad) { WDesc& w = t.d[wi++]; w.in_idx = in_idx; w.src_off = (unsigned)src_off; w.dst_off = (unsigned)dst; w.K = K; w.N = N; w.Npad = Npad; w.tile0 = nt; w.pad_ = 0; nt += (K / 64) * (Npad / 64); };
+  addw(IN_GA_WIN, 0, W_GA_IN, 1024, 2560, 2560); addw(IN_GA_WIN, 1024ull * 2560, W_GA_IN + 2560ull * 1024, 1024, 2560, 2560);
+  addw(IN_GA_WOUT, 0, W_GA_OUT, 1024, 1024, 1024); addw(IN_GA_WOUT, 1024ull * 1024, W_GA_OUT + 1024ull * 1024, 1024, 1024, 1024);
+  addw(IN_NA_WIN, 0, W_NA_IN, 1024, 4096, 4096); addw(IN_NA_WOUT, 0, W_NA_OUT, 1024, 1024, 1024);
+  addw(IN_ML_WIN, 0, W_ML_IN, 1024, 1856, 2048); addw(IN_ML_WUQ, 0, W_ML_UQ, 512, 1536, 1536); addw(IN_ML_WUKV, 0, W_ML_UKV, 256, 2048, 2048); addw(IN_ML_WOUT, 0, W_ML_OUT, 1024, 1024, 1024);
+  t.ntiles = nt; return t;
+}
+__device__ const WTab WTAB = make_wtab();
 
 __device__ const float INV_A[32] = {1.000000000e+00f, 7.498942614e-01f, 5.623413324e-01f, 4.216965139e-01f, 3.162277639e-01f, 2.371373773e-01f, 1.778279394e-01f, 1.333521307e-01f, 1.000000015e-01f, 7.498941571e-02f, 5.623413250e-02f, 4.216965288e-02f, 3.162277490e-02f, 2.371373773e-02f, 1.778279431e-02f, 1.333521493e-02f, 9.999999776e-03f, 7.498941850e-03f, 5.623413250e-03f, 4.216964822e-03f, 3.162277630e-03f, 2.371373586e-03f, 1.778279431e-03f, 1.333521446e-03f, 1.000000047e-03f, 7.498942432e-04f, 5.623413017e-04f, 4.216965172e-04f, 3.162277571e-04f, 2.371373703e-04f, 1.778279402e-04f, 1.333521504e-04f};
 __device__ const float INV_M[16] = {1.000000000e+00f, 5.623413324e-01f, 3.162277639e-01f, 1.778279394e-01f, 1.000000015e-01f, 5.623413250e-02f, 3.162277490e-02f, 1.778279431e-02f, 9.999999776e-03f, 5.623413250e-03f, 3.162277630e-03f, 1.778279431e-03f, 1.000000047e-03f, 5.623413017e-04f, 3.162277571e-04f, 1.778279402e-04f};
@@ -57,15 +115,10 @@
   for (int o = 32; o >= 1; o >>= 1) v += __shfl_xor(v, o);
   return v;
 }
-__device__ __forceinline__ const float* res_src(const Params& p, int layer, int row) {
+__device__ __forceinline__ const float* res_src(KP p, int layer, int row) {
   const int b = row / TPB, j = row - b * TPB;
-  if (j < CTX) return (layer == 0 ? p.ctx : (const float*)(p.ws + OFF_XSC)) + ((size_t)b * CTX + j) * DM;
-  return (layer == 0 ? p.x : (const float*)p.out) + ((size_t)b * SEQ + (j - CTX)) * DM;
-}
-__device__ __forceinline__ float* res_dst(const Params& p, int row) {
-  const int b = row / TPB, j = row - b * TPB;
-  if (j < CTX) return (float*)(p.ws + OFF_XSC) + ((size_t)b * CTX + j) * DM;
-  return p.out + ((size_t)b * SEQ + (j - CTX)) * DM;
+  if (j < CTX) return (layer == 0 ? p->in[IN_CTX] : (const float*)(p->ws + OFF_XSC)) + ((size_t)b * CTX + j) * DM;
+  return (layer == 0 ? p->in[IN_X] : (const float*)p->out) + ((size_t)b * SEQ + (j - CTX)) * DM;
 }
 
 namespace pg8 {
@@ -304,7 +357,7 @@
 
 template <int DQK, int DV, int MODE, int SD>
 __device__ __forceinline__ void attn_body(const bf16_t* __restrict__ Qb, int ldq, const bf16_t* __restrict__ Kp, const bf16_t* __restrict__ K2p, const bf16_t* __restrict__ Vp, int ldk,
-                                          int krow_base, bf16_t* __restrict__ OG, int ldo, int NT, int na_r0, char* lds, int tid) {
+                                          int krow_base, bf16_t* __restrict__ OG, int ldo, int NT, int na_r0, char* lds, int tid, int dummy) {
   constexpr int NQ = DQK / 16, NCB = DV / 32, SHM_K = 64 * DQK * 2, SHM_V = 64 * DV * 2, RB = DQK * 2;
   constexpr int NKC = DQK / 64, NVC = DV / 64;
   constexpr float SCALE = ScaleOf<DQK>::v;
@@ -391,6 +444,7 @@
   __syncthreads(); RESC(alB);
   finishSM(pB0, pB1, alB, l_reg, pa0, pa1, pa2, pa3); SBAR();
   pv_all<NCB>(o, vb0 + SHM_V, pa0, pa1, pa2, pa3);
+  if (dummy) { if (l_reg == 123.456f) OG[tid] = (bf16_t)(cvtpk(o[0][0], o[1][3]) & 0xffffu); return; }
   if (hi == 0) li_l[r32] = l_reg; asm volatile("s_waitcnt lgkmcnt(0)" ::: "memory");
   float rli[16];
 #pragma unroll
@@ -411,7 +465,7 @@
 
 template <int DQK, int DV>
 __device__ __forceinline__ void attn_body_seq(const bf16_t* __restrict__ Qb, int ldq, const bf16_t* __restrict__ Kp, const bf16_t* __restrict__ K2p, const bf16_t* __restrict__ Vp, int ldk,
-                                              int krow_base, bf16_t* __restrict__ OG, int ldo, int NT, char* lds, int tid) {
+                                              int krow_base, bf16_t* __restrict__ OG, int ldo, int NT, char* lds, int tid, int dummy) {
   constexpr int NQ = DQK / 16, NCB = DV / 32, SHM_K = 64 * DQK * 2, SHM_V = 64 * DV * 2, RB = DQK * 2;
   constexpr int NKC = DQK / 64, NVC = DV / 64;
   const int wid = tid >> 6, lane = tid & 63, r32 = lane & 31, hi = lane >> 5;
@@ -458,6 +512,7 @@
     if (j + 1 < NT) SWRITE(bsel ^ 1);
     __syncthreads();
   }
+  if (dummy) { if (l_reg == 123.456f) OG[tid] = (bf16_t)(cvtpk(o[0][0], o[1][3]) & 0xffffu); return; }
   if (hi == 0) li_l[r32] = l_reg; asm volatile("s_waitcnt lgkmcnt(0)" ::: "memory");
   float rli[16];
 #pragma unroll
@@ -474,13 +529,13 @@
 #undef KSW
 }
 
-__device__ __forceinline__ void phase_pre(const Params& p, char* lds, const int tid) {
+__device__ __forceinline__ void phase_pre(KP p, char* lds, const int tid) {
   float* tl = (float*)lds;
-  for (int tt = blockIdx.x; tt < p.ntiles_w; tt += gridDim.x) {
+  for (int tt = blockIdx.x; tt < WTAB.ntiles; tt += gridDim.x) {
     int di = 0;
-#pragma unroll
-    for (int i = 1; i < NWD; ++i) if (tt >= p.wd[i].tile0) di = i;
-    const float* src = p.wd[di].src; bf16_t* dst = (bf16_t*)(p.ws + OFF_W) + p.wd[di].dst; const int K = p.wd[di].K, N = p.wd[di].N, local = tt - p.wd[di].tile0;
+    for (int i = 1; i < NWD; ++i) if (tt >= WTAB.d[i].tile0) di = i;
+    const WDesc wd = WTAB.d[di];
+    const float* src = p->in[wd.in_idx] + wd.src_off; bf16_t* dst = (bf16_t*)(p->ws + OFF_W) + wd.dst_off; const int K = wd.K, N = wd.N, local = tt - wd.tile0;
     const int nkt = K >> 6, kt = local % nkt, ntile = local / nkt;
     const int kk = tid >> 3, n8 = (tid & 7) * 8;
     f32x4 a = {0.f, 0.f, 0.f, 0.f}, b = a;
@@ -494,13 +549,13 @@
     for (int i = 0; i < 8; ++i) v[i] = tl[n * 65 + k8 + i];
     *(bf16x8*)(dst + (size_t)(ntile * 64 + n) * K + kt * 64 + k8) = pack8(v);
   }
-  float* part = (float*)(p.ws + OFF_MODP);
+  float* part = (float*)(p->ws + OFF_MODP);
   for (int it = blockIdx.x; it < 4 * 16 * 6; it += gridDim.x) {
     const int nb = it % 6, kc = (it / 6) & 15, layer = it / 96;
     __syncthreads();
-    if (tid < 320) { const int s = tid >> 6, kk = tid & 63; const float cv = s < 4 ? p.c[s * DM + kc * 64 + kk] : p.c_ctx[kc * 64 + kk]; tl[tid] = silu_f(cv); }
-    __syncthreads();
-    const int n = nb * 512 + tid; const float* wp = p.mod_w + ((size_t)layer * DM + kc * 64) * 3072 + n;
+    if (tid < 320) { const int s = tid >> 6, kk = tid & 63; const float cv = s < 4 ? p->in[IN_C][s * DM + kc * 64 + kk] : p->in[IN_CCTX][kc * 64 + kk]; tl[tid] = silu_f(cv); }
+    __syncthreads();
+    const int n = nb * 512 + tid; const float* wp = p->in[IN_MODW] + ((size_t)layer * DM + kc * 64) * 3072 + n;
     float a0 = 0, a1 = 0, a2 = 0, a3 = 0, a4 = 0;
 #pragma unroll 8
     for (int kk = 0; kk < 64; ++kk) { const float w = wp[(size_t)kk * 3072]; a0 += tl[kk] * w; a1 += tl[64 + kk] * w; a2 += tl[128 + kk] * w; a3 += tl[192 + kk] * w; a4 += tl[256 + kk] * w; }
@@ -509,8 +564,8 @@
   }
   for (int i = blockIdx.x * NTHREADS + tid; i < 128 * 48; i += gridDim.x * NTHREADS) {
     int pos, f; float inv; float2* dstp;
-    if (i < 128 * 32) { pos = i >> 5; f = i & 31; inv = INV_A[f]; dstp = (float2*)(p.ws + OFF_TABA) + i; }
-    else { const int q = i - 128 * 32; pos = q >> 4; f = q & 15; inv = INV_M[f]; dstp = (float2*)(p.ws + OFF_TABM) + q; }
+    if (i < 128 * 32) { pos = i >> 5; f = i & 31; inv = INV_A[f]; dstp = (float2*)(p->ws + OFF_TABA) + i; }
+    else { const int q = i - 128 * 32; pos = q >> 4; f = q & 15; inv = INV_M[f]; dstp = (float2*)(p->ws + OFF_TABM) + q; }
     const float angf = (float)pos * inv;
     const double ang = (double)angf, k = __builtin_rint(ang * 0.15915494309189535), r = ang - k * 6.283185307179586476925287, r2 = r * r;
     double sn = r, cs = 1.0, ts = r, tc = 1.0;
@@ -519,19 +574,19 @@
     *dstp = make_float2((float)cs, (float)sn);
   }
 }
-__device__ __forceinline__ void phase_modfin(const Params& p, const int tid) {
-  const float* part = (const float*)(p.ws + OFF_MODP); float* mod = (float*)(p.ws + OFF_MOD);
+__device__ __forceinline__ void phase_modfin(KP p, const int tid) {
+  const float* part = (const float*)(p->ws + OFF_MODP); float* mod = (float*)(p->ws + OFF_MOD);
   for (int i = blockIdx.x * NTHREADS + tid; i < 4 * 5 * 3072; i += gridDim.x * NTHREADS) {
     const int n = i % 3072, layer = i / (5 * 3072);
-    float a = p.mod_b[layer * 3072 + n];
+    float a = p->in[IN_MODB][layer * 3072 + n];
 #pragma unroll
     for (int kc = 0; kc < 16; ++kc) a += part[(size_t)kc * (4 * 5 * 3072) + i];
     mod[i] = a;
   }
 }
-__device__ __forceinline__ void phase_norm(const Params& p, int layer, const int tid) {
+__device__ __forceinline__ void phase_norm(KP p, int layer, const int tid) {
   const int lane = tid & 63, gw = blockIdx.x * 8 + (tid >> 6), nw = gridDim.x * 8;
-  const float* mod = (const float*)(p.ws + OFF_MOD) + (size_t)layer * 5 * 3072; const float* g = p.norm_g + layer * DM; bf16_t* hb = (bf16_t*)(p.ws + OFF_HB);
+  const float* mod = (const float*)(p->ws + OFF_MOD) + (size_t)layer * 5 * 3072; const float* g = p->in[IN_NORMG] + layer * DM; bf16_t* hb = (bf16_t*)(p->ws + OFF_HB);
   for (int row = gw; row < T; row += nw) {
     const float* xr = res_src(p, layer, row);
     const int b = row / TPB, j = row - b * TPB; const float* m = mod + (j < CTX ? 4 : b) * 3072;
@@ -547,21 +602,21 @@
       u32x2 w = {cvtpk(y[0], y[1]), cvtpk(y[2], y[3])}; *(u32x2*)(hb + (size_t)row * DM + col) = w; }
   }
 }
-__device__ __forceinline__ void phase_final(const Params& p, const int tid) {
+__device__ __forceinline__ void phase_final(KP p, const int tid) {
   const int lane = tid & 63, gw = blockIdx.x * 8 + (tid >> 6), nw = gridDim.x * 8;
   for (int row = gw; row < NB * SEQ; row += nw) {
-    float* xr = p.out + (size_t)row * DM; f32x4 v[4]; float ss = 0;
+    float* xr = p->out + (size_t)row * DM; f32x4 v[4]; float ss = 0;
 #pragma unroll
     for (int i = 0; i < 4; ++i) { v[i] = *(const f32x4*)(xr + i * 256 + lane * 4); ss += v[i][0] * v[i][0] + v[i][1] * v[i][1] + v[i][2] * v[i][2] + v[i][3] * v[i][3]; }
     ss = wave_sum(ss); const float rstd = rsqrtf(ss * (1.f / DM) + EPS);
 #pragma unroll
-    for (int i = 0; i < 4; ++i) { const int col = i * 256 + lane * 4; const f32x4 gg = *(const f32x4*)(p.final_g + col); *(f32x4*)(xr + col) = v[i] * rstd * gg; }
-  }
-}
-__device__ __forceinline__ void phase_gqa_post(const Params& p, int j, const int tid) {
+    for (int i = 0; i < 4; ++i) { const int col = i * 256 + lane * 4; const f32x4 gg = *(const f32x4*)(p->in[IN_FINALG] + col); *(f32x4*)(xr + col) = v[i] * rstd * gg; }
+  }
+}
+__device__ __forceinline__ void phase_gqa_post(KP p, int j, const int tid) {
   const int lane = tid & 63, gw = blockIdx.x * 8 + (tid >> 6), nw = gridDim.x * 8, g4 = lane >> 4, i = lane & 15;
-  bf16_t* pj = (bf16_t*)(p.ws + OFF_PJ); const float2* tab = (const float2*)(p.ws + OFF_TABA);
-  const float* qg = p.ga_q_g + j * 128; const float* kg = p.ga_k_g + j * 128;
+  bf16_t* pj = (bf16_t*)(p->ws + OFF_PJ); const float2* tab = (const float2*)(p->ws + OFF_TABA);
+  const float* qg = p->in[IN_GA_QG] + j * 128; const float* kg = p->in[IN_GA_KG] + j * 128;
   for (int wi = gw; wi < T * 10 / 4; wi += nw) {
     const int hv = wi * 4 + g4, row = hv / 10, h = hv - row * 10;
     bf16_t* ptr = pj + (size_t)row * 2560 + h * 128 + i * 8;
@@ -581,9 +636,9 @@
     *(bf16x8*)ptr = pack8(y);
   }
 }
-__device__ __forceinline__ void phase_mla_post1(const Params& p, const int tid) {
+__device__ __forceinline__ void phase_mla_post1(KP p, const int tid) {
   const int lane = tid & 63, gw = blockIdx.x * 8 + (tid >> 6), nw = gridDim.x * 8;
-  bf16_t* pj = (bf16_t*)(p.ws + OFF_PJ); const float2* tab = (const float2*)(p.ws + OFF_TABM);
+  bf16_t* pj = (bf16_t*)(p->ws + OFF_PJ); const float2* tab = (const float2*)(p->ws + OFF_TABM); const float* qgp = p->in[IN_ML_QG]; const float* kvgp = p->in[IN_ML_KVG];
   for (int row = gw; row < T; row += nw) {
     bf16_t* pr = pj + (size_t)row * 2048;
     { const bf16x8 raw = *(const bf16x8*)(pr + lane * 8); float x[8]; float ss = 0;
@@ -591,14 +646,14 @@
       for (int e = 0; e < 8; ++e) { x[e] = bf2f(raw[e]); ss += x[e] * x[e]; }
       ss = wave_sum(ss); const float rstd = rsqrtf(ss * (1.f / 512.f) + EPS);
 #pragma unroll
-      for (int e = 0; e < 8; ++e) x[e] = x[e] * rstd * p.mla_q_g[lane * 8 + e];
+      for (int e = 0; e < 8; ++e) x[e] = x[e] * rstd * qgp[lane * 8 + e];
       *(bf16x8*)(pr + lane * 8) = pack8(x); }
     { const int l2 = lane & 31; const bf16x8 raw = *(const bf16x8*)(pr + 512 + l2 * 8); float x[8]; float ss = 0;
 #pragma unroll
       for (int e = 0; e < 8; ++e) { x[e] = bf2f(raw[e]); ss += x[e] * x[e]; }
       ss = wave_sum(ss) * 0.5f; const float rstd = rsqrtf(ss * (1.f / 256.f) + EPS);
 #pragma unroll
-      for (int e = 0; e < 8; ++e) x[e] = x[e] * rstd * p.mla_kv_g[l2 * 8 + e];
+      for (int e = 0; e < 8; ++e) x[e] = x[e] * rstd * kvgp[l2 * 8 + e];
       if (lane < 32) *(bf16x8*)(pr + 512 + l2 * 8) = pack8(x); }
     { const int b = row / TPB, jj = row - b * TPB; const bool lat = jj >= CTX; const int t = jj - CTX;
       const int l3 = lane & 7; const bf16x8 raw = *(const bf16x8*)(pr + 768 + l3 * 8);
@@ -609,9 +664,9 @@
       if (lat && lane < 8) *(bf16x8*)(pr + 768 + l3 * 8) = pack8(y); }
   }
 }
-__device__ __forceinline__ void phase_mla_post2(const Params& p, const int tid) {
+__device__ __forceinline__ void phase_mla_post2(KP p, const int tid) {
   const int lane = tid & 63, gw = blockIdx.x * 8 + (tid >> 6), nw = gridDim.x * 8, h = lane >> 3, i = lane & 7;
-  bf16_t* qm = (bf16_t*)(p.ws + OFF_QM); const float2* tab = (const float2*)(p.ws + OFF_TABM);
+  bf16_t* qm = (bf16_t*)(p->ws + OFF_QM); const float2* tab = (const float2*)(p->ws + OFF_TABM);
   for (int lr = gw; lr < NB * SEQ; lr += nw) {
     const int b = lr >> 13, t = lr & 8191; const size_t row = (size_t)b * TPB + CTX + t;
     bf16_t* ptr = qm + row * 1536 + h * 192 + 128 + i * 8; const bf16x8 raw = *(const bf16x8*)ptr;
@@ -622,8 +677,8 @@
     *(bf16x8*)ptr = pack8(y);
   }
 }
-__device__ __forceinline__ void phase_att_gqa(const Params& p, int need_ctx, char* lds, const int tid) {
-  bf16_t* pj = (bf16_t*)(p.ws + OFF_PJ);
+__device__ __forceinline__ void phase_att_gqa(KP p, int need_ctx, int dummy, char* lds, const int tid) {
+  bf16_t* pj = (bf16_t*)(p->ws + OFF_PJ);
   const int nit = 1024 + (need_ctx ? 32 : 0);
   for (int it = blockIdx.x; it < nit; it += gridDim.x) {
     int b, h, row0, nt;
@@ -631,11 +686,11 @@
     else { const int q = it - 1024; b = q >> 3; h = q & 7; row0 = b * TPB; nt = CTX / 64; }
     __syncthreads();
     attn_body<128, 128, 0, 2>(pj + (size_t)row0 * 2560 + h * 128, 2560, pj + 1024 + (h >> 2) * 128, nullptr, pj + 1280 + (h >> 2) * 128, 2560, b * TPB,
-                           pj + (size_t)row0 * 2560 + 1536 + h * 128, 2560, nt, 0, lds, tid);
-  }
-}
-__device__ __forceinline__ void phase_att_mla(const Params& p, int need_ctx, char* lds, const int tid) {
-  bf16_t* pj = (bf16_t*)(p.ws + OFF_PJ); bf16_t* kvm = pj + (size_t)T * 2048; bf16_t* qm = (bf16_t*)(p.ws + OFF_QM);
+                           pj + (size_t)row0 * 2560 + 1536 + h * 128, 2560, nt, 0, lds, tid, dummy);
+  }
+}
+__device__ __forceinline__ void phase_att_mla(KP p, int need_ctx, int dummy, char* lds, const int tid) {
+  bf16_t* pj = (bf16_t*)(p->ws + OFF_PJ); bf16_t* kvm = pj + (size_t)T * 2048; bf16_t* qm = (bf16_t*)(p->ws + OFF_QM);
   const int nit = 1024 + (need_ctx ? 32 : 0);
   for (int it = blockIdx.x; it < nit; it += gridDim.x) {
     int b, h, row0, nt;
@@ -643,66 +698,134 @@
     else { const int q = it - 1024; b = q >> 3; h = q & 7; row0 = b * TPB; nt = CTX / 64; }
     __syncthreads();
     attn_body_seq<192, 128>(qm + (size_t)row0 * 1536 + h * 192, 1536, kvm + h * 256, pj + 768, kvm + h * 256 + 128, 2048, b * TPB,
-                            pj + (size_t)row0 * 2048 + 832 + h * 128, 2048, nt, lds, tid);
-  }
-}
-__device__ __forceinline__ void phase_att_na(const Params& p, int need_ctx, char* lds, const int tid) {
-  bf16_t* pj = (bf16_t*)(p.ws + OFF_PJ);
+                            pj + (size_t)row0 * 2048 + 832 + h * 128, 2048, nt, lds, tid, dummy);
+  }
+}
+__device__ __forceinline__ void phase_att_na(KP p, int need_ctx, int dummy, char* lds, const int tid) {
+  bf16_t* pj = (bf16_t*)(p->ws + OFF_PJ);
   float* bias_l = (float*)(lds + 2 * 8192 + 2 * 8192 + 8 * 64 * 4);
   const int nit = 2048 + (need_ctx ? 64 : 0);
   for (int it = blockIdx.x; it < nit; it += gridDim.x) {
     __syncthreads();
     if (it < 2048) {
       const int b = it >> 9, h = (it >> 5) & 15, r0 = (it & 31) * 4, row0 = b * TPB + CTX + r0 * 64;
-      if (tid < 15 * 32) { const int ro = tid >> 5, co = tid & 31; bias_l[tid] = co < 31 ? p.na_rpb[(h * 15 + ro) * 31 + co] * 8.f : 0.f; }
+      if (tid < 15 * 32) { const int ro = tid >> 5, co = tid & 31; bias_l[tid] = co < 31 ? p->in[IN_NA_RPB][(h * 15 + ro) * 31 + co] * 8.f : 0.f; }
       attn_body<64, 64, 1, 2>(pj + (size_t)row0 * 4096 + h * 64, 4096, pj + 1024 + h * 64, nullptr, pj + 2048 + h * 64, 4096, b * TPB,
-                           pj + (size_t)row0 * 4096 + 3072 + h * 64, 4096, 16, r0, lds, tid);
+                           pj + (size_t)row0 * 4096 + 3072 + h * 64, 4096, 16, r0, lds, tid, dummy);
     } else {
       const int q = it - 2048, b = q >> 4, h = q & 15, row0 = b * TPB;
       attn_body<64, 64, 0, 2>(pj + (size_t)row0 * 4096 + h * 64, 4096, pj + 1024 + h * 64, nullptr, pj + 2048 + h * 64, 4096, b * TPB,
-                           pj + (size_t)row0 * 4096 + 3072 + h * 64, 4096, 4, 0, lds, tid);
+                           pj + (size_t)row0 * 4096 + 3072 + h * 64, 4096, 4, 0, lds, tid, dummy);
     }
   }
 }
 
-__global__ void __launch_bounds__(NTHREADS, 2) fwd_megakernel(const Params p) {
+#define XB_TMO      128
+#define XB_XCNT(j)  (256  + 64 * (j))
+#define XB_XSUB(j)  (1280 + 64 * (j))
+#define XB_XGEN(j)  (2304 + 64 * (j))
+#define XB_TOP      3328
+#define XB_TOPGEN   3392
+#define XCD_BAR_WORDS 3456
+#define XB_SPIN_CAP (1u << 18)
+__device__ __forceinline__ unsigned xb_ld(unsigned* p)              { return __hip_atomic_load(p, __ATOMIC_RELAXED, __HIP_MEMORY_SCOPE_AGENT); }
+__device__ __forceinline__ unsigned xb_add(unsigned* p, unsigned v) { return __hip_atomic_fetch_add(p, v, __ATOMIC_RELAXED, __HIP_MEMORY_SCOPE_AGENT); }
+__device__ __forceinline__ unsigned xb_xcc_id() { return (unsigned)__builtin_amdgcn_s_getreg((3 << 11) | 20) & 0xFu; }
+#define XB_SPIN(cond, bar) do { unsigned _sp = 0; while (cond) { __builtin_amdgcn_s_sleep(1); \
+    if ((++_sp & 255u) == 0u) { if (xb_ld(&(bar)[XB_TMO])) break; if (_sp > XB_SPIN_CAP) { atomicAdd(&(bar)[XB_TMO], 1u); break; } } } } while (0)
+struct XcdBarrier { unsigned* bar; unsigned x; volatile LAS unsigned* st; };
+__device__ __forceinline__ XcdBarrier xcd_barrier_post(unsigned* bar, volatile LAS unsigned* st) {
+    XcdBarrier b; b.bar = bar; b.x = xb_xcc_id(); b.st = st;
+    if (threadIdx.x == 0) (void)xb_add(&bar[XB_XCNT(b.x)], 1u);
+    return b;
+}
+__device__ __forceinline__ void xcd_barrier_complete(unsigned* bar, unsigned x, unsigned& nloc, unsigned& nx) {
+    const unsigned G = gridDim.x * gridDim.y * gridDim.z;
+    unsigned sum, cnt, mine, sp = 0u;
+    for (;;) {
+        sum = 0u; cnt = 0u; mine = 0u;
+#pragma unroll
+        for (unsigned j = 0; j < 16; ++j) { const unsigned c = xb_ld(&bar[XB_XCNT(j)]); sum += c; cnt += (c > 0u) ? 1u : 0u; mine = (j == x) ? c : mine; }
+        if (sum == G) break;
+        __builtin_amdgcn_s_sleep(1);
+        if ((++sp & 255u) == 0u) { if (xb_ld(&bar[XB_TMO])) break; if (sp > XB_SPIN_CAP) { atomicAdd(&bar[XB_TMO], 1u); break; } }
+    }
+    nloc = mine > 0u ? mine : 1u; nx = cnt > 0u ? cnt : 1u;
+}
+__device__ __forceinline__ void xcd_barrier(const XcdBarrier& b) {
+    asm volatile("s_waitcnt vmcnt(0)" ::: "memory");
+    __syncthreads();
+    if (threadIdx.x == 0) {
+        unsigned* bar = b.bar;
+        __builtin_amdgcn_s_waitcnt(0);
+        unsigned nloc = b.st[0], nx = b.st[1];
+        if (nloc == 0u) { xcd_barrier_complete(bar, b.x, nloc, nx); b.st[0] = nloc; b.st[1] = nx; }
+        const unsigned old = xb_add(&bar[XB_XSUB(b.x)], 1u);
+        const unsigned gen = old / nloc;
+        if (old + 1u == (gen + 1u) * nloc) {
+            __builtin_amdgcn_fence(__ATOMIC_RELEASE, "agent");
+            asm volatile("s_waitcnt vmcnt(0)" ::: "memory");
+            const unsigned og = xb_add(&bar[XB_TOP], 1u);
+            const unsigned tg = og / nx;
+            if (og + 1u == (tg + 1u) * nx) xb_add(&bar[XB_TOPGEN], 1u);
+            else XB_SPIN(xb_ld(&bar[XB_TOPGEN]) == tg, bar);
+            __builtin_amdgcn_fence(__ATOMIC_ACQUIRE, "agent");
+            xb_add(&bar[XB_XGEN(b.x)], 1u);
+            asm volatile("s_waitcnt vmcnt(0)" ::: "memory");
+        } else {
+            XB_SPIN(xb_ld(&bar[XB_XGEN(b.x)]) == gen, bar);
+            __builtin_amdgcn_fence(__ATOMIC_ACQUIRE, "agent");
+            asm volatile("s_waitcnt vmcnt(0)" ::: "memory");
+        }
+    }
+    __syncthreads();
+}
+
+__global__ void __launch_bounds__(NTHREADS, 2) fwd_megakernel(const Params p_unused) {
   extern __shared__ __attribute__((aligned(16))) unsigned char shm[];
   cg::grid_group grid = cg::this_grid();
   char* lds = (char*)shm;
-  for (int oi = 0; oi < p.nops; ++oi) {
-    const Op op = p.ops[oi];
-    int tid = threadIdx.x; asm volatile("" : "+v"(tid));
+  __shared__ uint4 xb_words;
+  if (threadIdx.x == 0) xb_words = make_uint4(0u, 0u, 0u, 0u);
+  __syncthreads();
+  XcdBarrier xb;
+  { KP p0 = (KP)__builtin_amdgcn_kernarg_segment_ptr(); xb = xcd_barrier_post((unsigned*)(p0->ws + OFF_BAR), (volatile LAS unsigned*)&xb_words); }
 #ifndef PHM
 #define PHM 0xffff
 #endif
 #define PH(k) if constexpr (((PHM) >> (k)) & 1)
+  for (int oi = 0; oi < PROG.n; ++oi) {
+    const Op op = PROG.ops[oi];
+    int tid = threadIdx.x; asm volatile("" : "+v"(tid));
+    KP p = (KP)__builtin_amdgcn_kernarg_segment_ptr(); asm volatile("" : "+s"(p));
+    char* ws = p->ws;
     switch (op.type) {
       case OP_PRE: PH(0) phase_pre(p, lds, tid); break;
       case OP_MODFIN: PH(1) phase_modfin(p, tid); break;
       case OP_NORM: PH(2) phase_norm(p, op.i0, tid); break;
       case OP_GEMM_BF: case OP_GEMM_BF_NOSYNC: PH(3) {
-        pg8::Gemm g{(const bf16_t*)op.p0, (const bf16_t*)op.p1, T, op.i0, op.i1, op.i2};
+        pg8::Gemm g{(const bf16_t*)(ws + op.a), (const bf16_t*)(ws + op.b), T, op.i0, op.i1, op.i2};
         pg8::StaticOrder S; S.init(T, op.i0, (int)gridDim.x, (int)blockIdx.x);
-        pg8::EpiBf16 E{(bf16_t*)op.p2, op.i0};
+        pg8::EpiBf16 E{(bf16_t*)(ws + op.o), op.i0};
         pg8::gemm_phase<pg8::EpiBf16>((LAS unsigned char*)shm, g, S, E, tid);
       } break;
       case OP_GEMM_RES: PH(4) {
-        pg8::Gemm g{(const bf16_t*)op.p0, (const bf16_t*)op.p1, T, DM, DM, op.i2};
+        pg8::Gemm g{(const bf16_t*)(ws + op.a), (const bf16_t*)(ws + op.b), T, DM, DM, op.i2};
         pg8::StaticOrder S; S.init(T, DM, (int)gridDim.x, (int)blockIdx.x);
-        float* xsc = (float*)(p.ws + OFF_XSC);
-        pg8::EpiResid E{op.i0 == 0 ? p.x : (const float*)p.out, op.i0 == 0 ? p.ctx : (const float*)xsc, p.out, xsc, (const float*)(p.ws + OFF_MOD) + (size_t)op.i0 * 5 * 3072};
+        float* xsc = (float*)(ws + OFF_XSC); float* outp = p->out;
+        pg8::EpiResid E{op.i0 == 0 ? p->in[IN_X] : (const float*)outp, op.i0 == 0 ? p->in[IN_CTX] : (const float*)xsc, outp, xsc, (const float*)(ws + OFF_MOD) + (size_t)op.i0 * 5 * 3072};
         pg8::gemm_phase<pg8::EpiResid>((LAS unsigned char*)shm, g, S, E, tid);
       } break;
       case OP_GQA_POST: PH(5) phase_gqa_post(p, op.i0, tid); break;
-      case OP_ATT_GQA: PH(6) phase_att_gqa(p, op.i0, lds, tid); break;
-      case OP_ATT_NA: PH(7) phase_att_na(p, op.i0, lds, tid); break;
+      case OP_ATT_GQA: PH(6) phase_att_gqa(p, op.i0, op.i1, lds, tid); break;
+      case OP_ATT_NA: PH(7) phase_att_na(p, op.i0, op.i1, lds, tid); break;
       case OP_MLA_POST1: PH(8) phase_mla_post1(p, tid); break;
       case OP_MLA_POST2: PH(9) phase_mla_post2(p, tid); break;
-      case OP_ATT_MLA: PH(10) phase_att_mla(p, op.i0, lds, tid); break;
+      case OP_ATT_MLA: PH(10) phase_att_mla(p, op.i0, op.i1, lds, tid); break;
       case OP_FINAL: PH(11) phase_final(p, tid); break;
       default: break;
     }
-    if (op.type != OP_GEMM_BF_NOSYNC) grid.sync(); else __syncthreads();
+    if (op.type == OP_GEMM_BF_NOSYNC) __syncthreads(); else if (oi == 0) grid.sync(); else xcd_barrier(xb);
   }
 }
 
@@ -719,49 +842,10 @@
     grid_blocks = cus;
   }
   Params p; memset(&p, 0, sizeof(p));
-  const float* const* in = (const float* const*)d_in;
-  p.x = in[0]; p.c = in[1]; p.ctx = in[2]; p.c_ctx = in[3]; p.mod_w = in[4]; p.mod_b = in[5]; p.norm_g = in[6]; p.final_g = in[7];
-  const float* ga_w_in = in[8]; p.ga_q_g = in[9]; p.ga_k_g = in[10]; const float* ga_w_out = in[11];
-  const float* na_w_in = in[12]; p.na_rpb = in[13]; const float* na_w_out = in[14];
-  const float* mla_w_in = in[15]; p.mla_q_g = in[16]; p.mla_kv_g = in[17]; const float* mla_w_uq = in[18]; const float* mla_w_ukv = in[19]; const float* mla_w_out = in[20];
+  if (n_in != N_IN) { fprintf(stderr, "kernel_launch: expected %d inputs, got %d\n", (int)N_IN, n_in); return; }
+  for (int i = 0; i < N_IN; ++i) p.in[i] = (const float*)d_in[i];
   p.out = (float*)d_out; p.ws = (char*)d_ws;
-  int nt = 0, wi = 0;
-  auto addw = [&](const float* src, size_t dst, int K, int N, int Npad) { WDesc& w = p.wd[wi++]; w.src = src; w.dst = dst; w.K = K; w.N = N; w.Npad = Npad; w.tile0 = nt; nt += (K / 64) * (Npad / 64); };
-  addw(ga_w_in, W_GA_IN, 1024, 2560, 2560); addw(ga_w_in + 1024ull * 2560, W_GA_IN + 2560ull * 1024, 1024, 2560, 2560);
-  addw(ga_w_out, W_GA_OUT, 1024, 1024, 1024); addw(ga_w_out + 1024ull * 1024, W_GA_OUT + 1024ull * 1024, 1024, 1024, 1024);
-  addw(na_w_in, W_NA_IN, 1024, 4096, 4096); addw(na_w_out, W_NA_OUT, 1024, 1024, 1024);
-  addw(mla_w_in, W_ML_IN, 1024, 1856, 2048); addw(mla_w_uq, W_ML_UQ, 512, 1536, 1536); addw(mla_w_ukv, W_ML_UKV, 256, 2048, 2048); addw(mla_w_out, W_ML_OUT, 1024, 1024, 1024);
-  p.ntiles_w = nt;
-  char* ws = (char*)d_ws; bf16_t* W = (bf16_t*)(ws + OFF_W); bf16_t* hb = (bf16_t*)(ws + OFF_HB); bf16_t* pj = (bf16_t*)(ws + OFF_PJ); bf16_t* qm = (bf16_t*)(ws + OFF_QM);
-  int no = 0;
-  auto add = [&](int type, int i0, int i1, int i2, const void* p0, const void* p1, const void* p2) { Op& o = p.ops[no++]; o.type = type; o.i0 = i0; o.i1 = i1; o.i2 = i2;
-    o.p0 = (unsigned long long)(uintptr_t)p0; o.p1 = (unsigned long long)(uintptr_t)p1; o.p2 = (unsigned long long)(uintptr_t)p2; o.p3 = 0; };
-  add(OP_PRE, 0, 0, 0, nullptr, nullptr, nullptr);
-  add(OP_MODFIN, 0, 0, 0, nullptr, nullptr, nullptr);
-  for (int i = 0; i < DEPTH; ++i) {
-    const int kind = i % 3, j = i / 3, need_ctx = i < DEPTH - 1;
-    add(OP_NORM, i, 0, 0, nullptr, nullptr, nullptr);
-    if (kind == 0) {
-      add(OP_GEMM_BF, 2560, 1024, 1024, hb, W + W_GA_IN + (size_t)j * 2560 * 1024, pj);
-      add(OP_GQA_POST, j, 0, 0, nullptr, nullptr, nullptr);
-      add(OP_ATT_GQA, need_ctx, 0, 0, nullptr, nullptr, nullptr);
-      add(OP_GEMM_RES, i, 0, 2560, pj + 1536, W + W_GA_OUT + (size_t)j * 1024 * 1024, nullptr);
-    } else if (kind == 1) {
-      add(OP_GEMM_BF, 4096, 1024, 1024, hb, W + W_NA_IN, pj);
-      add(OP_ATT_NA, need_ctx, 0, 0, nullptr, nullptr, nullptr);
-      add(OP_GEMM_RES, i, 0, 4096, pj + 3072, W + W_NA_OUT, nullptr);
-    } else {
-      add(OP_GEMM_BF, 2048, 1024, 1024, hb, W + W_ML_IN, pj);
-      add(OP_MLA_POST1, 0, 0, 0, nullptr, nullptr, nullptr);
-      add(OP_GEMM_BF_NOSYNC, 1536, 512, 2048, pj, W + W_ML_UQ, qm);
-      add(OP_GEMM_BF, 2048, 256, 2048, pj + 512, W + W_ML_UKV, pj + (size_t)T * 2048);
-      add(OP_MLA_POST2, 0, 0, 0, nullptr, nullptr, nullptr);
-      add(OP_ATT_MLA, need_ctx, 0, 0, nullptr, nullptr, nullptr);
-      add(OP_GEMM_RES, i, 0, 2048, pj + 832, W + W_ML_OUT, nullptr);
-    }
-  }
-  add(OP_FINAL, 0, 0, 0, nullptr, nullptr, nullptr);
-  p.nops = no;
+  hipMemsetAsync((char*)d_ws + OFF_BAR, 0, XCD_BAR_WORDS * 4, stream);
   void* args[] = {&p};
   hipError_t e = hipLaunchCooperativeKernel((const void*)fwd_megakernel, dim3(grid_blocks), dim3(NTHREADS), args, LDS_BYTES, stream);
   if (e != hipSuccess) fprintf(stderr, "kernel_launch: cooperative launch failed: %s (grid %d)\n", hipGetErrorString(e), grid_blocks);
```

After: 7.171 ms. -4.5%, faster.
